# Kernel optimization log

Hardware: AMD Instinct MI355X
Metric: run time of the kernel (lower is better)

## Reference

```python
"""One layer of a hybrid autoregressive decoder trunk.

Parallel token mixers (Griffin-style gated merge):
  - mixer A: Griffin recurrent block (GeLU gate branch x [conv1d(width 4) -> RG-LRU])
  - mixer B: stick-breaking attention (no softmax, no positional encoding, QK-norm)
followed by a dense SwiGLU FFN and a Gemma-3n-style gated per-layer input embedding.

Inputs:
  x : (BATCH, SEQ, D_MODEL) float32 residual stream
  p : (DEPTH, BATCH, SEQ, PLE_DIM) float32 per-layer input embeddings
  plus all learned parameters (leading DEPTH axis).
Output: (BATCH, SEQ, D_MODEL)
"""
import math
import jax, jax.numpy as jnp
from jax import lax
import numpy as np

D_MODEL = 2048
BATCH = 2
SEQ = 4096
DEPTH = 1

PLE_DIM = 256
N_HEADS = 16
HEAD_DIM = 128
D_ATTN = N_HEADS * HEAD_DIM
D_RNN = ((4 * D_MODEL // 3 + 255) // 256) * 256
N_RNN_BLOCKS = 16
RNN_BLOCK = D_RNN // N_RNN_BLOCKS
CONV_WIDTH = 4
LRU_C = 8.0
D_FF = ((8 * D_MODEL + 3 * 256 - 1) // (3 * 256)) * 256
Q_BLOCK = 128
EPS = 1e-6

IN_WIDTHS = (D_RNN, D_RNN, D_ATTN, D_ATTN, D_ATTN, D_MODEL, D_MODEL)
D_IN = sum(IN_WIDTHS)
IN_SPLIT_POINTS = tuple(int(v) for v in np.cumsum(IN_WIDTHS)[:-1])


def rmsnorm(x, g):
    x32 = x.astype(jnp.float32)
    r = x32 * lax.rsqrt(jnp.mean(x32 * x32, axis=-1, keepdims=True) + EPS)
    return (r * g.astype(jnp.float32)).astype(x.dtype)


def causal_depthwise_conv(x, w, b):
    S = x.shape[1]
    xp = jnp.pad(x, ((0, 0), (CONV_WIDTH - 1, 0), (0, 0)))
    y = sum(xp[:, k:k + S, :] * w[k] for k in range(CONV_WIDTH))
    return y + b


def rg_lru(x, w_a, b_a, w_x, b_x, lam):
    B, S, _ = x.shape
    xb = x.reshape(B, S, N_RNN_BLOCKS, RNN_BLOCK)
    r = jax.nn.sigmoid(jnp.einsum('bsnc,ncd->bsnd', xb, w_a).reshape(B, S, D_RNN) + b_a)
    i = jax.nn.sigmoid(jnp.einsum('bsnc,ncd->bsnd', xb, w_x).reshape(B, S, D_RNN) + b_x)
    log_a = (-LRU_C * r.astype(jnp.float32) * jax.nn.softplus(-lam.astype(jnp.float32)))
    a = jnp.exp(log_a)
    u = jnp.sqrt(-jnp.expm1(2.0 * log_a)) * (i * x).astype(jnp.float32)

    def combine(c1, c2):
        a1, b1 = c1
        a2, b2 = c2
        return a1 * a2, a2 * b1 + b2

    _, h = lax.associative_scan(combine, (a, u), axis=1)
    return h.astype(x.dtype)


def head_rmsnorm(x, g):
    x32 = x.astype(jnp.float32)
    r = x32 * lax.rsqrt(jnp.mean(x32 * x32, axis=-1, keepdims=True) + EPS)
    return (r * g.astype(jnp.float32)).astype(x.dtype)


def stick_breaking_attention(q, k, v):
    S = q.shape[2]
    scale = 1.0 / math.sqrt(HEAD_DIM)
    outs = []
    for blk in range(S // Q_BLOCK):
        t0 = blk * Q_BLOCK
        tk = t0 + Q_BLOCK
        qb = q[:, :, t0:tk]
        kb = k[:, :, :tk]
        vb = v[:, :, :tk]
        z = jnp.einsum('bhqd,bhkd->bhqk', qb, kb).astype(jnp.float32) * scale
        q_pos = t0 + jnp.arange(Q_BLOCK)[:, None]
        k_pos = jnp.arange(tk)[None, :]
        causal = k_pos < q_pos
        log_keep = jnp.where(causal, jax.nn.log_sigmoid(-z), 0.0)
        incl = lax.cumsum(log_keep, axis=3, reverse=True)
        excl = jnp.concatenate([incl[..., 1:], jnp.zeros_like(incl[..., :1])], axis=-1)
        w = jnp.where(causal, jnp.exp(jax.nn.log_sigmoid(z) + excl), 0.0)
        outs.append(jnp.einsum('bhqk,bhkd->bhqd', w.astype(vb.dtype), vb))
    return jnp.concatenate(outs, axis=2)


def setup_inputs(seed: int = 0) -> dict:
    key = jax.random.key(seed)
    ks = jax.random.split(key, 24)
    f32 = jnp.float32

    def nrm(k, shape, fan_in):
        return jax.random.normal(k, shape, f32) * (fan_in ** -0.5)

    def gain(k, shape):
        return 1.0 + 0.02 * jax.random.normal(k, shape, f32)

    u = jax.random.uniform(ks[9], (DEPTH, D_RNN), f32, 0.9, 0.999)
    s = u ** (1.0 / LRU_C)
    lru_lambda = jnp.log(s) - jnp.log1p(-s)

    return {
        "x": jax.random.normal(ks[0], (BATCH, SEQ, D_MODEL), f32),
        "p": jax.random.normal(ks[1], (DEPTH, BATCH, SEQ, PLE_DIM), f32),
        "g_mix": gain(ks[2], (DEPTH, D_MODEL)),
        "w_in": nrm(ks[3], (DEPTH, D_MODEL, D_IN), D_MODEL),
        "conv_w": nrm(ks[4], (DEPTH, CONV_WIDTH, D_RNN), CONV_WIDTH),
        "conv_b": 0.02 * jax.random.normal(ks[5], (DEPTH, D_RNN), f32),
        "w_rg_a": nrm(ks[6], (DEPTH, N_RNN_BLOCKS, RNN_BLOCK, RNN_BLOCK), RNN_BLOCK),
        "b_rg_a": 0.02 * jax.random.normal(ks[7], (DEPTH, D_RNN), f32),
        "w_rg_x": nrm(ks[8], (DEPTH, N_RNN_BLOCKS, RNN_BLOCK, RNN_BLOCK), RNN_BLOCK),
        "b_rg_x": 0.02 * jax.random.normal(ks[10], (DEPTH, D_RNN), f32),
        "lru_lambda": lru_lambda,
        "q_gain": gain(ks[11], (DEPTH, HEAD_DIM)),
        "k_gain": gain(ks[12], (DEPTH, HEAD_DIM)),
        "w_rnn_out": nrm(ks[13], (DEPTH, D_RNN, D_MODEL), D_RNN),
        "w_attn_out": nrm(ks[14], (DEPTH, D_ATTN, D_MODEL), D_ATTN),
        "w_o": nrm(ks[15], (DEPTH, D_MODEL, D_MODEL), D_MODEL),
        "g_ffn": gain(ks[16], (DEPTH, D_MODEL)),
        "w_ffn_gu": nrm(ks[17], (DEPTH, D_MODEL, 2 * D_FF), D_MODEL),
        "w_ffn_down": nrm(ks[18], (DEPTH, D_FF, D_MODEL), D_FF),
        "g_ple": gain(ks[19], (DEPTH, D_MODEL)),
        "w_ple_gate": nrm(ks[20], (DEPTH, D_MODEL, D_MODEL), D_MODEL),
        "w_ple_proj": nrm(ks[21], (DEPTH, PLE_DIM, D_MODEL), PLE_DIM),
    }


def reference(x, p, g_mix, w_in, conv_w, conv_b, w_rg_a, b_rg_a, w_rg_x, b_rg_x,
              lru_lambda, q_gain, k_gain, w_rnn_out, w_attn_out, w_o, g_ffn,
              w_ffn_gu, w_ffn_down, g_ple, w_ple_gate, w_ple_proj):
    B, S, _ = x.shape
    for i in range(DEPTH):
        h = rmsnorm(x, g_mix[i])
        proj = h @ w_in[i]
        x_r, g_r, q, k, v, gate_r, gate_a = jnp.split(proj, IN_SPLIT_POINTS, axis=-1)

        xc = causal_depthwise_conv(x_r, conv_w[i], conv_b[i])
        y_r = jax.nn.gelu(g_r) * rg_lru(xc, w_rg_a[i], b_rg_a[i], w_rg_x[i], b_rg_x[i], lru_lambda[i])
        y_r = y_r @ w_rnn_out[i]

        q = head_rmsnorm(q.reshape(B, S, N_HEADS, HEAD_DIM).transpose(0, 2, 1, 3), q_gain[i])
        k = head_rmsnorm(k.reshape(B, S, N_HEADS, HEAD_DIM).transpose(0, 2, 1, 3), k_gain[i])
        v = v.reshape(B, S, N_HEADS, HEAD_DIM).transpose(0, 2, 1, 3)
        o = stick_breaking_attention(q, k, v)
        y_a = o.transpose(0, 2, 1, 3).reshape(B, S, D_ATTN) @ w_attn_out[i]

        mix = jax.nn.sigmoid(gate_r) * y_r + jax.nn.sigmoid(gate_a) * y_a
        x = x + mix @ w_o[i]

        h = rmsnorm(x, g_ffn[i])
        gu = h @ w_ffn_gu[i]
        g, u = jnp.split(gu, 2, axis=-1)
        x = x + (jax.nn.silu(g) * u) @ w_ffn_down[i]

        ple_gate = jax.nn.sigmoid(rmsnorm(x, g_ple[i]) @ w_ple_gate[i])
        x = x + ple_gate * (p[i] @ w_ple_proj[i])
    return x
```

## Files before the change

### kernel.hip

```cpp
#include <hip/hip_runtime.h>
#include <hip/hip_cooperative_groups.h>
#include <cstdio>
#include <cstdint>

typedef unsigned short bf16_t;
typedef float f32x4 __attribute__((ext_vector_type(4)));
typedef unsigned u32x4 __attribute__((ext_vector_type(4)));
typedef unsigned u32x2 __attribute__((ext_vector_type(2)));
typedef short bf16x8 __attribute__((ext_vector_type(8)));
typedef short s16x4 __attribute__((ext_vector_type(4)));
typedef float f32x16 __attribute__((ext_vector_type(16)));
#define LAS __attribute__((address_space(3)))

constexpr int SEQ = 4096, NBATCH = 2, M = NBATCH * SEQ, DM = 2048, DR = 2816, DIN = 15872, DFF = 5632, PLE = 256, NH = 16, HD = 128;
constexpr int NRB = 16, RB = 176, RBP = 192, NCHUNK = 32, CHUNK = 128;
constexpr float EPS = 1e-6f;
constexpr float LOG2E = 1.4426950408889634f, LN2 = 0.6931471805599453f;

constexpr size_t MiB = (size_t)1 << 20;
constexpr size_t WS_WRO = 0, WS_WAO = 11 * MiB, WS_WO = 19 * MiB, WS_WGU = 27 * MiB, WS_WDN = 71 * MiB, WS_WPG = 93 * MiB, WS_WPP = 101 * MiB, WS_WRA = 102 * MiB, WS_WRX = 102 * MiB + 1536 * 1024;
constexpr size_t WS_W1 = 106 * MiB, WS_HB = 168 * MiB, WS_QN = 200 * MiB, WS_KN = 232 * MiB, WS_VV = 264 * MiB, WS_XR = 296 * MiB, WS_GG = 340 * MiB, WS_SGR = 384 * MiB, WS_SGA = 416 * MiB, WS_PB = 448 * MiB, WS_SMALL = 460 * MiB, WS_END = 464 * MiB;
constexpr size_t WS_XC = WS_W1, WS_OB = WS_HB, WS_MIXA = WS_QN, WS_PP = WS_VV, WS_AR = WS_SGA, WS_MIXB = WS_W1, WS_X1B = WS_GG, WS_X2B = WS_GG, WS_ACT = WS_W1;
constexpr size_t SM_SSQ1 = 0, SM_SSQ2 = 32768, SM_SUMM = 65536;

__device__ __forceinline__ float bf2f(bf16_t b) { return __uint_as_float((unsigned)b << 16); }
__device__ __forceinline__ bf16_t f2bf(float f) { unsigned u = __float_as_uint(f); return (bf16_t)((u + 0x7fffu + ((u >> 16) & 1u)) >> 16); }
__device__ __forceinline__ float rbf(float f) { return bf2f(f2bf(f)); }
__device__ __forceinline__ float sigmoidf_(float x) { return __builtin_amdgcn_rcpf(1.0f + __builtin_amdgcn_exp2f(-x * LOG2E)); }
__device__ __forceinline__ float gelu_tanh(float x) { const float y = 0.7978845608028654f * (x + 0.044715f * x * x * x); return x * __builtin_amdgcn_rcpf(1.0f + __builtin_amdgcn_exp2f(-2.0f * LOG2E * y)); }
__device__ __forceinline__ float softplusf_(float z) { return fmaxf(z, 0.f) + LN2 * __builtin_amdgcn_logf(1.0f + __builtin_amdgcn_exp2f(-fabsf(z) * LOG2E)); }
__device__ __forceinline__ float wave_sum(float v) {
#pragma unroll
    for (int o = 1; o < 64; o <<= 1) v += __shfl_xor(v, o);
    return v;
}

__global__ __launch_bounds__(256) void nv_rmsnorm(const float* __restrict__ x, const float* __restrict__ g, bf16_t* __restrict__ out) {
    const int row = blockIdx.x * 4 + (threadIdx.x >> 6), lane = threadIdx.x & 63;
    const float* xr = x + (size_t)row * DM;
    float s = 0.f;
    for (int c = lane; c < DM; c += 64) { const float v = xr[c]; s += v * v; }
    s = wave_sum(s);
    const float rs = 1.0f / sqrtf(s * (1.0f / DM) + EPS);
    for (int c = lane; c < DM; c += 64) out[(size_t)row * DM + c] = f2bf(xr[c] * rs * g[c]);
}
__global__ __launch_bounds__(256) void nv_cvt(const float* __restrict__ in, bf16_t* __restrict__ out, int n) {
    for (int i = blockIdx.x * 256 + threadIdx.x; i < n; i += gridDim.x * 256) out[i] = f2bf(in[i]);
}
__global__ __launch_bounds__(256) void nv_rowssq(const float* __restrict__ x, float* __restrict__ ssq) {
    const int row = blockIdx.x * 4 + (threadIdx.x >> 6), lane = threadIdx.x & 63;
    float s = 0.f;
    for (int c = lane; c < DM; c += 64) { const float v = x[(size_t)row * DM + c]; s += v * v; }
    s = wave_sum(s);
    if (lane == 0) ssq[row] = s;
}

struct NvEpi {
    int mode;
    bf16_t* O; int ldo;
    float* F; int ldf;
    const bf16_t* G; int ldg;
    const float* X;
    const float* P;
    const float* ssq;
    __device__ __forceinline__ void operator()(int m, int n, float a0, float a1) const {
        switch (mode) {
            case 0: O[(size_t)m * ldo + n] = f2bf(a0); break;
            case 1: O[(size_t)m * ldo + n] = f2bf(gelu_tanh(a0)); break;
            case 2: O[(size_t)m * ldo + n] = f2bf(sigmoidf_(a0)); break;
            case 3: F[(size_t)m * ldf + n] = bf2f(G[(size_t)m * ldg + n]) * a0; break;
            case 4: F[(size_t)m * ldf + n] = a0; break;
            case 5: O[(size_t)m * ldo + n] = f2bf(F[(size_t)m * ldf + n] + bf2f(G[(size_t)m * ldg + n]) * a0); break;
            case 6: { const float v = X[(size_t)m * ldf + n] + a0; F[(size_t)m * ldf + n] = v; O[(size_t)m * ldo + n] = f2bf(v); } break;
            case 7: { const float rs = 1.0f / sqrtf(ssq[m] * (1.0f / DM) + EPS); const float g = rs * a0, u = rs * a1; O[(size_t)m * ldo + n] = f2bf(g * sigmoidf_(g) * u); } break;
            case 8: { const float rs = 1.0f / sqrtf(ssq[m] * (1.0f / DM) + EPS); F[(size_t)m * ldf + n] = X[(size_t)m * ldf + n] + sigmoidf_(rs * a0) * P[(size_t)m * ldf + n]; } break;
        }
    }
};
template <int NB>
__global__ __launch_bounds__(256) void nv_gemm(const bf16_t* __restrict__ A, int lda, const float* __restrict__ W0, const float* __restrict__ W1, int ldw, const float* __restrict__ ks, int K, NvEpi epi) {
    __shared__ float As[16][68];
    __shared__ float Bs[NB][16][68];
    const int tid = threadIdx.x, tx = tid & 15, ty = tid >> 4;
    const int m0 = blockIdx.y * 64, n0 = blockIdx.x * 64;
    float acc[NB][4][4];
#pragma unroll
    for (int b = 0; b < NB; ++b)
#pragma unroll
        for (int i = 0; i < 4; ++i)
#pragma unroll
            for (int j = 0; j < 4; ++j) acc[b][i][j] = 0.f;
    for (int k0 = 0; k0 < K; k0 += 16) {
        { const int r = tid >> 2, kk = (tid & 3) * 4; const bf16_t* ap = A + (size_t)(m0 + r) * lda + k0 + kk;
#pragma unroll
          for (int j = 0; j < 4; ++j) As[kk + j][r] = bf2f(ap[j]); }
        { const int kk = tid >> 4, nn = (tid & 15) * 4; const float sc = ks ? ks[k0 + kk] : 1.0f;
          const f32x4 w0 = *(const f32x4*)(W0 + (size_t)(k0 + kk) * ldw + n0 + nn);
#pragma unroll
          for (int j = 0; j < 4; ++j) Bs[0][kk][nn + j] = rbf(w0[j] * sc);
          if (NB == 2) { const f32x4 w1 = *(const f32x4*)(W1 + (size_t)(k0 + kk) * ldw + n0 + nn);
#pragma unroll
              for (int j = 0; j < 4; ++j) Bs[NB - 1][kk][nn + j] = rbf(w1[j] * sc); } }
        __syncthreads();
#pragma unroll
        for (int kk = 0; kk < 16; ++kk) {
            const f32x4 a = *(const f32x4*)&As[kk][ty * 4];
#pragma unroll
            for (int b = 0; b < NB; ++b) { const f32x4 w = *(const f32x4*)&Bs[b][kk][tx * 4];
#pragma unroll
                for (int i = 0; i < 4; ++i)
#pragma unroll
                    for (int j = 0; j < 4; ++j) acc[b][i][j] += a[i] * w[j]; }
        }
        __syncthreads();
    }
#pragma unroll
    for (int i = 0; i < 4; ++i)
#pragma unroll
        for (int j = 0; j < 4; ++j) epi(m0 + ty * 4 + i, n0 + tx * 4 + j, acc[0][i][j], acc[NB - 1][i][j]);
}
__global__ __launch_bounds__(256) void nv_headnorm(bf16_t* __restrict__ q, const float* __restrict__ gain, float extra) {
    const int idx = blockIdx.x * 4 + (threadIdx.x >> 6), lane = threadIdx.x & 63;
    bf16_t* p = q + (size_t)idx * HD;
    const float a = bf2f(p[lane]), b = bf2f(p[lane + 64]);
    const float s = wave_sum(a * a + b * b);
    const float rs = 1.0f / sqrtf(s * (1.0f / HD) + EPS) * extra;
    p[lane] = f2bf(a * rs * gain[lane]); p[lane + 64] = f2bf(b * rs * gain[lane + 64]);
}
__global__ __launch_bounds__(256) void nv_conv(const bf16_t* __restrict__ xr, const float* __restrict__ cw, const float* __restrict__ cb, bf16_t* __restrict__ xc) {
    const size_t total = (size_t)M * DR;
    for (size_t i = (size_t)blockIdx.x * 256 + threadIdx.x; i < total; i += (size_t)gridDim.x * 256) {
        const int m = (int)(i / DR), c = (int)(i % DR), s = m & (SEQ - 1);
        float acc = cb[c];
#pragma unroll
        for (int j = 0; j < 4; ++j) { const int sj = s - 3 + j; if (sj >= 0) acc += cw[j * DR + c] * bf2f(xr[(size_t)(m - 3 + j) * DR + c]); }
        xc[i] = f2bf(acc);
    }
}
__global__ __launch_bounds__(256) void nv_attn(const bf16_t* __restrict__ qn, const bf16_t* __restrict__ kn, const bf16_t* __restrict__ vv, bf16_t* __restrict__ ob) {
    const int gw = blockIdx.x * 4 + (threadIdx.x >> 6), lane = threadIdx.x & 63;
    const int t = gw & (SEQ - 1), h = (gw >> 12) & 15, b = gw >> 16;
    const size_t rowb = (size_t)b * SEQ;
    const bf16_t* qp = qn + (rowb + t) * DM + h * HD;
    const float q0 = bf2f(qp[lane]), q1 = bf2f(qp[lane + 64]);
    float o0 = 0.f, o1 = 0.f, R = 0.f;
    for (int s = t - 1; s >= 0; --s) {
        const bf16_t* kp = kn + (rowb + s) * DM + h * HD;
        const float z = wave_sum(q0 * bf2f(kp[lane]) + q1 * bf2f(kp[lane + 64]));
        const float sp = softplusf_(z);
        const float w = __builtin_amdgcn_exp2f((z - sp + R) * LOG2E);
        const bf16_t* vp = vv + (rowb + s) * DM + h * HD;
        const float wb = rbf(w);
        o0 += wb * bf2f(vp[lane]); o1 += wb * bf2f(vp[lane + 64]);
        R -= sp;
        if (R < -88.0f) break;
    }
    bf16_t* op = ob + (rowb + t) * DM + h * HD;
    op[lane] = f2bf(o0); op[lane + 64] = f2bf(o1);
}
__global__ __launch_bounds__(192) void nv_rnn(const bf16_t* __restrict__ xc, const bf16_t* __restrict__ gg, const float* __restrict__ wa, const float* __restrict__ ba, const float* __restrict__ wx, const float* __restrict__ bx,
                                              const float* __restrict__ lam, bf16_t* __restrict__ ar) {
    __shared__ float xs[RB];
    const int b = blockIdx.x >> 4, n = blockIdx.x & 15, d = threadIdx.x;
    const bool act = d < RB;
    const int ch = n * RB + (act ? d : 0);
    const float* wap = wa + (size_t)n * RB * RB + (act ? d : 0);
    const float* wxp = wx + (size_t)n * RB * RB + (act ? d : 0);
    const float bav = ba[ch], bxv = bx[ch];
    const float l = lam[ch];
    const float cl = 8.0f * (fmaxf(-l, 0.f) + log1pf(expf(-fabsf(l))));
    float h = 0.f;
    for (int s = 0; s < SEQ; ++s) {
        const size_t m = (size_t)b * SEQ + s;
        __syncthreads();
        if (act) xs[d] = bf2f(xc[m * DR + n * RB + d]);
        __syncthreads();
        float sa = 0.f, sx = 0.f;
        for (int c = 0; c < RB; ++c) { const float xv = xs[c]; sa += xv * rbf(wap[(size_t)c * RB]); sx += xv * rbf(wxp[(size_t)c * RB]); }
        const float r = sigmoidf_(sa + bav), ig = sigmoidf_(sx + bxv);
        const float la = -cl * r;
        const float a = expf(la);
        const float u = sqrtf(-expm1f(2.0f * la)) * (ig * xs[act ? d : 0]);
        h = a * h + u;
        if (act) ar[m * DR + ch] = f2bf(bf2f(gg[m * DR + ch]) * h);
    }
}

#define ONE_LAUNCH 1
#define FASTMASK 2047
namespace pg8 {
#define PG8_LAS __attribute__((address_space(3)))
typedef unsigned short bf16_t;
typedef short bf16x8 __attribute__((ext_vector_type(8)));
typedef float f32x4 __attribute__((ext_vector_type(4)));
typedef unsigned u32x4 __attribute__((ext_vector_type(4)));
constexpr int BM = 256, BK = 64, HALF = 128, HTB = HALF * BK * 2  , STAGE_BYTES = 8 * HTB, NXCD = 8, WGM = 8;

__host__ __device__ __forceinline__ int lds_byte(int r, int c) { const int st = (r >> 4) * 2 + (c >> 5), rr = r & 15, cc = c & 31, ob = rr * 64 + cc * 2; return st * 1024 + (ob ^ (((ob >> 9) & 1) << 5)); }
__host__ __device__ __forceinline__ void stage_rc(int b, int& R, int& C) { const int st = b / 1024, sb = b % 1024, swz = sb ^ (((sb >> 9) & 1) << 5); R = (st >> 1) * 16 + swz / 64; C = (st & 1) * 32 + (swz % 64) / 2; }
__host__ __device__ __forceinline__ int perm32(int rho) { const int n = rho >> 4, i = rho & 15; return 8 * (i >> 2) + 4 * n + (i & 3); }

struct Unit { int pm, pn; };
struct Gemm { const bf16_t* A; const bf16_t* Bt; int M, N, K; };

struct StaticOrder {
    int nM, nN, nwg, G, c;
    __host__ __device__ void init(int M, int N, int G_, int c_) { nM = M / BM; nN = N / BM; nwg = nM * nN; G = G_; c = c_; }
    __host__ __device__ bool next(int i, Unit& u) const {
        const long L = (long)i * G + c; if (L >= nwg) return false;
        int wgid = (int)L; { const int q = nwg / NXCD, r = nwg % NXCD, xcd = wgid % NXCD, off = wgid / NXCD; wgid = (xcd < r ? xcd * (q + 1) : r * (q + 1) + (xcd - r) * q) + off; }
        const int nig = WGM * nN, gid = wgid / nig, fm = gid * WGM, gsz = (nM - fm) < WGM ? (nM - fm) : WGM;
        u.pm = fm + ((wgid % nig) % gsz); u.pn = (wgid % nig) / gsz; return true;
    }
    __device__ __forceinline__ void a_ready(const Unit&) const {}
    __device__ __forceinline__ void done(const Unit&) const {}
};


__device__ __forceinline__ unsigned cvt_pk_bf16(float lo, float hi) { unsigned r; asm volatile("v_cvt_pk_bf16_f32 %0, %1, %2" : "=v"(r) : "v"(lo), "v"(hi)); return r; }
__device__ __forceinline__ float bflo(unsigned w) { return __uint_as_float(w << 16); }
__device__ __forceinline__ float bfhi(unsigned w) { return __uint_as_float(w & 0xffff0000u); }
__device__ __forceinline__ float sig_(float x) { return __builtin_amdgcn_rcpf(1.0f + __builtin_amdgcn_exp2f(-x * 1.4426950408889634f)); }
__device__ __forceinline__ float gelu_t(float x) { const float y = 0.7978845608028654f * (x + 0.044715f * x * x * x); return x * __builtin_amdgcn_rcpf(1.0f + __builtin_amdgcn_exp2f(-2.0f * 1.4426950408889634f * y)); }
__device__ __forceinline__ u32x4 pack8(const f32x4& v0, const f32x4& v1) { u32x4 w; w.x = cvt_pk_bf16(v0[0], v0[1]); w.y = cvt_pk_bf16(v0[2], v0[3]); w.z = cvt_pk_bf16(v1[0], v1[1]); w.w = cvt_pk_bf16(v1[2], v1[3]); return w; }

struct Epi1 {
    static constexpr bool PERM = true, AFTER_DRAIN = false;
    bf16_t *xr, *gg, *qn, *kn, *vv, *sgr, *sga; const float *qgain, *kgain; PG8_LAS float* xch;
    __device__ __forceinline__ void operator()(const f32x4 (&acc)[2][2][4][2], const Unit& u, int wr, int wc, int fr, int fq) const {
        const int pn = u.pn;
        int kind, ld, colt; bf16_t* base;
        if (pn < 11) { kind = 0; base = xr; ld = 2816; colt = pn * 256; }
        else if (pn < 22) { kind = 1; base = gg; ld = 2816; colt = (pn - 11) * 256; }
        else if (pn < 30) { kind = 2; base = qn; ld = 2048; colt = (pn - 22) * 256; }
        else if (pn < 38) { kind = 3; base = kn; ld = 2048; colt = (pn - 30) * 256; }
        else if (pn < 46) { kind = 0; base = vv; ld = 2048; colt = (pn - 38) * 256; }
        else if (pn < 54) { kind = 4; base = sgr; ld = 2048; colt = (pn - 46) * 256; }
        else { kind = 4; base = sga; ld = 2048; colt = (pn - 54) * 256; }
        float rst[2][4][2]; f32x4 gv[2];
#pragma unroll
        for (int ai = 0; ai < 2; ++ai)
#pragma unroll
            for (int m = 0; m < 4; ++m) { rst[ai][m][0] = 1.f; rst[ai][m][1] = 1.f; }
        gv[0] = (f32x4){1.f, 1.f, 1.f, 1.f}; gv[1] = gv[0];
        if (kind == 2 || kind == 3) {
#pragma unroll
            for (int ai = 0; ai < 2; ++ai)
#pragma unroll
                for (int m = 0; m < 4; ++m)
#pragma unroll
                    for (int bj = 0; bj < 2; ++bj) { const f32x4 a = acc[ai][bj][m][0], b = acc[ai][bj][m][1];
                        float s = (a[0] * a[0] + a[1] * a[1]) + (a[2] * a[2] + a[3] * a[3]) + (b[0] * b[0] + b[1] * b[1]) + (b[2] * b[2] + b[3] * b[3]);
                        s += __shfl_xor(s, 16); s += __shfl_xor(s, 32);
                        if (fq == 0) xch[((ai * HALF + wr * 64 + m * 16 + fr) * 2 + bj) * 4 + wc] = s; }
            asm volatile("s_waitcnt lgkmcnt(0)" ::: "memory"); __builtin_amdgcn_s_barrier(); asm volatile("" ::: "memory");
            const float extra = kind == 2 ? 0.08838834764831845f : 1.0f;
#pragma unroll
            for (int ai = 0; ai < 2; ++ai)
#pragma unroll
                for (int m = 0; m < 4; ++m)
#pragma unroll
                    for (int bj = 0; bj < 2; ++bj) { const f32x4 t = *(const PG8_LAS f32x4*)&xch[((ai * HALF + wr * 64 + m * 16 + fr) * 2 + bj) * 4];
                        rst[ai][m][bj] = extra * __builtin_amdgcn_rsqf(((t[0] + t[1]) + (t[2] + t[3])) * (1.0f / 128.0f) + 1e-6f); }
            const float* gp = (kind == 2 ? qgain : kgain) + wc * 32 + 8 * fq; gv[0] = *(const f32x4*)gp; gv[1] = *(const f32x4*)(gp + 4);
        }
        bf16_t* rowp = base + (size_t)(u.pm * BM + wr * 64 + fr) * ld + colt + wc * 32 + 8 * fq;
        const size_t step16 = (size_t)16 * ld;
#pragma unroll
        for (int ai = 0; ai < 2; ++ai) {
#pragma unroll
            for (int m = 0; m < 4; ++m) {
#pragma unroll
                for (int bj = 0; bj < 2; ++bj) { f32x4 v0 = acc[ai][bj][m][0], v1 = acc[ai][bj][m][1];
                    if (kind == 1) {
#pragma unroll
                        for (int j = 0; j < 4; ++j) { v0[j] = gelu_t(v0[j]); v1[j] = gelu_t(v1[j]); } }
                    else if (kind == 4) {
#pragma unroll
                        for (int j = 0; j < 4; ++j) { v0[j] = sig_(v0[j]); v1[j] = sig_(v1[j]); } }
                    else { v0 = v0 * rst[ai][m][bj] * gv[0]; v1 = v1 * rst[ai][m][bj] * gv[1]; }
                    *(u32x4*)(rowp + bj * HALF) = pack8(v0, v1); }
                rowp += step16;
                __builtin_amdgcn_sched_barrier(0); }
            rowp += step16 * 4; }
    }
};
struct EpiMixA {
    static constexpr bool PERM = false, AFTER_DRAIN = false;
    float* F; const bf16_t* G; int ld;
    __device__ __forceinline__ void operator()(const f32x4 (&acc)[2][2][4][2], const Unit& u, int wr, int wc, int fr, int fq) const {
        const int row0 = u.pm * BM + wr * 64 + fr, col0 = u.pn * BM + wc * 32 + 4 * fq;
#pragma unroll
        for (int ai = 0; ai < 2; ++ai)
#pragma unroll
            for (int m = 0; m < 4; ++m) { const size_t off = (size_t)(row0 + ai * HALF + m * 16) * ld + col0;
#pragma unroll
                for (int bj = 0; bj < 2; ++bj)
#pragma unroll
                    for (int n = 0; n < 2; ++n) { const size_t o = off + bj * HALF + n * 16; f32x4 v = acc[ai][bj][m][n];
                        if (G) { const u32x2 g = *(const u32x2*)(G + o); v = v * (f32x4){bflo(g.x), bfhi(g.x), bflo(g.y), bfhi(g.y)}; }
                        *(f32x4*)(F + o) = v; } }
    }
};
struct EpiMixB {
    static constexpr bool PERM = true, AFTER_DRAIN = false;
    bf16_t* O; const float* F; const bf16_t* G; int ld;
    __device__ __forceinline__ void operator()(const f32x4 (&acc)[2][2][4][2], const Unit& u, int wr, int wc, int fr, int fq) const {
        const int row0 = u.pm * BM + wr * 64 + fr, col0 = u.pn * BM + wc * 32 + 8 * fq;
#pragma unroll
        for (int ai = 0; ai < 2; ++ai)
#pragma unroll
            for (int m = 0; m < 4; ++m) { const size_t off = (size_t)(row0 + ai * HALF + m * 16) * ld + col0;
#pragma unroll
                for (int bj = 0; bj < 2; ++bj) { const size_t o = off + bj * HALF;
                    const f32x4 f0 = *(const f32x4*)(F + o), f1 = *(const f32x4*)(F + o + 4); const u32x4 g = *(const u32x4*)(G + o);
                    const f32x4 v0 = f0 + acc[ai][bj][m][0] * (f32x4){bflo(g.x), bfhi(g.x), bflo(g.y), bfhi(g.y)};
                    const f32x4 v1 = f1 + acc[ai][bj][m][1] * (f32x4){bflo(g.z), bfhi(g.z), bflo(g.w), bfhi(g.w)};
                    *(u32x4*)(O + o) = pack8(v0, v1); } }
    }
};
struct EpiRes {
    static constexpr bool PERM = false, AFTER_DRAIN = false;
    const float* X; float* Fout; bf16_t* O; float* ssq; int ld;
    __device__ __forceinline__ void operator()(const f32x4 (&acc)[2][2][4][2], const Unit& u, int wr, int wc, int fr, int fq) const {
        const int row0 = u.pm * BM + wr * 64 + fr, col0 = u.pn * BM + wc * 32 + 4 * fq;
#pragma unroll
        for (int ai = 0; ai < 2; ++ai)
#pragma unroll
            for (int m = 0; m < 4; ++m) { const int row = row0 + ai * HALF + m * 16; const size_t off = (size_t)row * ld + col0; float s = 0.f;
#pragma unroll
                for (int bj = 0; bj < 2; ++bj)
#pragma unroll
                    for (int n = 0; n < 2; ++n) { const size_t o = off + bj * HALF + n * 16; const f32x4 v = *(const f32x4*)(X + o) + acc[ai][bj][m][n];
                        *(f32x4*)(Fout + o) = v; u32x2 w; w.x = cvt_pk_bf16(v[0], v[1]); w.y = cvt_pk_bf16(v[2], v[3]); *(u32x2*)(O + o) = w;
                        s += (v[0] * v[0] + v[1] * v[1]) + (v[2] * v[2] + v[3] * v[3]); }
                s += __shfl_xor(s, 16); s += __shfl_xor(s, 32);
                if (fq == 0) unsafeAtomicAdd(ssq + row, s); }
    }
};
struct EpiFfn {
    static constexpr bool PERM = true, AFTER_DRAIN = false;
    bf16_t* O; const float* ssq; int ldo;
    __device__ __forceinline__ void operator()(const f32x4 (&acc)[2][2][4][2], const Unit& u, int wr, int wc, int fr, int fq) const {
        const int row0 = u.pm * BM + wr * 64 + fr, col0 = u.pn * HALF + wc * 32 + 8 * fq;
#pragma unroll
        for (int ai = 0; ai < 2; ++ai)
#pragma unroll
            for (int m = 0; m < 4; ++m) { const int row = row0 + ai * HALF + m * 16; const float rs = __builtin_amdgcn_rsqf(ssq[row] * (1.0f / 2048.0f) + 1e-6f);
                f32x4 v[2];
#pragma unroll
                for (int n = 0; n < 2; ++n)
#pragma unroll
                    for (int j = 0; j < 4; ++j) { const float g = rs * acc[ai][0][m][n][j], uu = rs * acc[ai][1][m][n][j]; v[n][j] = g * sig_(g) * uu; }
                *(u32x4*)(O + (size_t)row * ldo + col0) = pack8(v[0], v[1]); }
    }
};
struct EpiPle {
    static constexpr bool PERM = false, AFTER_DRAIN = false;
    const float* X; const float* P; float* out; const float* ssq; int ld;
    __device__ __forceinline__ void operator()(const f32x4 (&acc)[2][2][4][2], const Unit& u, int wr, int wc, int fr, int fq) const {
        const int row0 = u.pm * BM + wr * 64 + fr, col0 = u.pn * BM + wc * 32 + 4 * fq;
#pragma unroll
        for (int ai = 0; ai < 2; ++ai)
#pragma unroll
            for (int m = 0; m < 4; ++m) { const int row = row0 + ai * HALF + m * 16; const size_t off = (size_t)row * ld + col0; const float rs = __builtin_amdgcn_rsqf(ssq[row] * (1.0f / 2048.0f) + 1e-6f);
#pragma unroll
                for (int bj = 0; bj < 2; ++bj)
#pragma unroll
                    for (int n = 0; n < 2; ++n) { const size_t o = off + bj * HALF + n * 16; const f32x4 xv = *(const f32x4*)(X + o), pv = *(const f32x4*)(P + o); f32x4 r;
#pragma unroll
                        for (int j = 0; j < 4; ++j) r[j] = xv[j] + sig_(rs * acc[ai][bj][m][n][j]) * pv[j];
                        *(f32x4*)(out + o) = r; } }
    }
};
template <class Epi, class Sched, bool ALIGN_EPI = false, bool SP2 = false>
__device__ __forceinline__ void gemm_phase(PG8_LAS unsigned char* lds, const Gemm g, const Sched& S, const Epi& E) {
    const int tid = threadIdx.x, wid = __builtin_amdgcn_readfirstlane(tid >> 6), lane = tid & 63, wr = wid >> 2, wc = wid & 3, fr = lane & 15, fq = lane >> 4;
    const int K = g.K, nt = K / BK;
    unsigned voffA[2], voffB[2];
#pragma unroll
    for (int i = 0; i < 2; ++i) { int R, C; stage_rc(tid * 16 + i * 8192, R, C); const int Rb = Epi::PERM ? ((R & ~31) + perm32(R & 31)) : R;
        voffA[i] = (unsigned)(R * K + C) * 2u; voffB[i] = (unsigned)(Rb * K + C) * 2u; }
    const size_t kstep = (size_t)(BK * 2);
    const size_t hstep = (size_t)HALF * K * 2;
    const size_t tstep = 2 * hstep;
    const unsigned ldsw = (unsigned)wid * 1024u;
    const int aoff = lds_byte(wr * 64 + fr, fq * 8), boff = lds_byte(wc * 32 + fr, fq * 8);
#define PG8_SA(b, h) (((b) * 2 + (h)) * HTB)
#define PG8_SB(b, h) ((4 + (b) * 2 + (h)) * HTB)
#define PG8_STAGE(bufoff, gbase, voff) do { _Pragma("unroll") for (int _i = 0; _i < 2; ++_i) \
        __builtin_amdgcn_global_load_lds((const unsigned*)((const char*)(gbase) + (voff)[_i]), (PG8_LAS unsigned*)(lds + (bufoff) + ldsw + _i * 8192), 16, 0, 0); } while (0)
#define PG8_LDA(dst, b, h) do { _Pragma("unroll") for (int m = 0; m < 4; ++m) _Pragma("unroll") for (int k = 0; k < 2; ++k) dst[m][k] = *(const PG8_LAS bf16x8*)(lds + PG8_SA(b, h) + aoff + m * 2048 + k * 1024); } while (0)
#define PG8_LDB(dst, b, h) do { _Pragma("unroll") for (int n = 0; n < 2; ++n) _Pragma("unroll") for (int k = 0; k < 2; ++k) dst[n][k] = *(const PG8_LAS bf16x8*)(lds + PG8_SB(b, h) + boff + n * 2048 + k * 1024); } while (0)
#define PG8_MMA(ai, bj, At, Bt) do { __builtin_amdgcn_s_setprio(1); _Pragma("unroll") for (int m = 0; m < 4; ++m) _Pragma("unroll") for (int n = 0; n < 2; ++n) _Pragma("unroll") for (int k = 0; k < 2; ++k) \
        acc[ai][bj][m][n] = __builtin_amdgcn_mfma_f32_16x16x32_bf16(Bt[n][k], At[m][k], acc[ai][bj][m][n], 0, 0, 0); __builtin_amdgcn_s_setprio(0); } while (0)
#define PG8_WAIT_V(n) asm volatile("s_waitcnt vmcnt(" #n ")" ::: "memory")
#define PG8_WAIT_L(n) asm volatile("s_waitcnt lgkmcnt(" #n ")" ::: "memory")
#define PG8_BAR __builtin_amdgcn_s_barrier()
#define PG8_SCHED __builtin_amdgcn_sched_barrier(0)
    Unit cur, nxt; int ui = 0;
    if (!S.next(0, cur)) return;
    f32x4 acc[2][2][4][2];
#pragma unroll
    for (int a = 0; a < 2; ++a)
#pragma unroll
        for (int b = 0; b < 2; ++b)
#pragma unroll
            for (int m = 0; m < 4; ++m)
#pragma unroll
                for (int n = 0; n < 2; ++n) acc[a][b][m][n] = (f32x4){0.f, 0.f, 0.f, 0.f};
    bf16x8 At[4][2], B0[2][2], B1[2][2];
    const char* cA = (const char*)g.A + (size_t)cur.pm * tstep; const char* cB = (const char*)g.Bt + (size_t)cur.pn * tstep;
    S.a_ready(cur);
    if constexpr (SP2) {
        PG8_STAGE(PG8_SB(0, 0), cB, voffB); PG8_STAGE(PG8_SB(0, 1), cB + hstep, voffB); PG8_STAGE(PG8_SA(0, 0), cA, voffA); PG8_STAGE(PG8_SA(0, 1), cA + hstep, voffA);
        if (wr == 1) PG8_BAR;
        PG8_WAIT_V(2); PG8_BAR;
        PG8_STAGE(PG8_SB(1, 0), cB + kstep, voffB); PG8_STAGE(PG8_SA(1, 0), cA + kstep, voffA); PG8_STAGE(PG8_SB(1, 1), cB + hstep + kstep, voffB);
        PG8_WAIT_V(6); PG8_BAR;
    } else {
        PG8_STAGE(PG8_SB(0, 0), cB, voffB); PG8_STAGE(PG8_SA(0, 0), cA, voffA); PG8_STAGE(PG8_SB(0, 1), cB + hstep, voffB); PG8_STAGE(PG8_SA(0, 1), cA + hstep, voffA);
        if (wr == 1) PG8_BAR;
        PG8_WAIT_V(4); PG8_BAR;
        PG8_STAGE(PG8_SB(1, 0), cB + kstep, voffB); PG8_STAGE(PG8_SA(1, 0), cA + kstep, voffA); PG8_STAGE(PG8_SB(1, 1), cB + hstep + kstep, voffB);
        PG8_WAIT_V(6); PG8_BAR;
    }
    for (;;) {
        const bool has_next = S.next(ui + 1, nxt);
        const char* nA = has_next ? (const char*)g.A + (size_t)nxt.pm * tstep : cA; const char* nB = has_next ? (const char*)g.Bt + (size_t)nxt.pn * tstep : cB;
        for (int t = 0; t < nt; t += 2) {
            const bool last = (t == nt - 2);
            const char* a1 = cA + (size_t)(t + 1) * kstep;
            const char* a2 = last ? nA : cA + (size_t)(t + 2) * kstep; const char* b2 = last ? nB : cB + (size_t)(t + 2) * kstep;
            const char* a3 = a2 + kstep; const char* b3 = b2 + kstep;
            if (last && has_next) S.a_ready(nxt);
            if constexpr (SP2) {
            PG8_LDB(B0, 0, 0); PG8_LDB(B1, 0, 1); PG8_SCHED; PG8_LDA(At, 0, 0); PG8_STAGE(PG8_SA(1, 1), a1 + hstep, voffA);
            PG8_WAIT_V(8); PG8_WAIT_L(0); PG8_BAR; PG8_MMA(0, 0, At, B0); PG8_MMA(0, 1, At, B1); PG8_BAR; PG8_SCHED;
            PG8_LDA(At, 0, 1); PG8_STAGE(PG8_SB(0, 0), b2, voffB); PG8_STAGE(PG8_SB(0, 1), b2 + hstep, voffB); PG8_STAGE(PG8_SA(0, 0), a2, voffA);
            PG8_WAIT_V(8); PG8_WAIT_L(0); PG8_BAR; PG8_MMA(1, 0, At, B0); PG8_MMA(1, 1, At, B1); PG8_BAR; PG8_SCHED;
            PG8_LDB(B0, 1, 0); PG8_LDB(B1, 1, 1); PG8_SCHED; PG8_LDA(At, 1, 0); PG8_STAGE(PG8_SA(0, 1), a2 + hstep, voffA);
            PG8_WAIT_V(8); PG8_WAIT_L(0); PG8_BAR; PG8_MMA(0, 0, At, B0); PG8_MMA(0, 1, At, B1); PG8_BAR; PG8_SCHED;
            PG8_LDA(At, 1, 1); PG8_STAGE(PG8_SB(1, 0), b3, voffB); PG8_STAGE(PG8_SB(1, 1), b3 + hstep, voffB); PG8_STAGE(PG8_SA(1, 0), a3, voffA);
            PG8_WAIT_V(8); PG8_WAIT_L(0); PG8_BAR; PG8_MMA(1, 0, At, B0); PG8_MMA(1, 1, At, B1); PG8_BAR; PG8_SCHED;
            } else {
            PG8_LDB(B0, 0, 0); PG8_SCHED; PG8_LDA(At, 0, 0); PG8_STAGE(PG8_SA(1, 1), a1 + hstep, voffA);
            PG8_WAIT_L(8); PG8_BAR; PG8_WAIT_L(0); PG8_MMA(0, 0, At, B0); PG8_BAR; PG8_SCHED;
            PG8_LDB(B1, 0, 1); PG8_STAGE(PG8_SB(0, 0), b2, voffB);
            PG8_BAR; PG8_WAIT_L(0); PG8_MMA(0, 1, At, B1); PG8_BAR;
            PG8_LDA(At, 0, 1); PG8_STAGE(PG8_SA(0, 0), a2, voffA);
            PG8_BAR; PG8_WAIT_L(0); PG8_MMA(1, 0, At, B0); PG8_BAR; PG8_SCHED;
            PG8_STAGE(PG8_SB(0, 1), b2 + hstep, voffB);
            PG8_WAIT_V(6); PG8_BAR; PG8_MMA(1, 1, At, B1); PG8_BAR;
            PG8_LDB(B0, 1, 0); PG8_SCHED; PG8_LDA(At, 1, 0); PG8_STAGE(PG8_SA(0, 1), a2 + hstep, voffA);
            PG8_WAIT_L(8); PG8_BAR; PG8_WAIT_L(0); PG8_MMA(0, 0, At, B0); PG8_BAR; PG8_SCHED;
            PG8_LDB(B1, 1, 1); PG8_STAGE(PG8_SB(1, 0), b3, voffB);
            PG8_BAR; PG8_WAIT_L(0); PG8_MMA(0, 1, At, B1); PG8_BAR;
            PG8_LDA(At, 1, 1); PG8_STAGE(PG8_SA(1, 0), a3, voffA);
            PG8_BAR; PG8_WAIT_L(0); PG8_MMA(1, 0, At, B0); PG8_BAR; PG8_SCHED;
            PG8_STAGE(PG8_SB(1, 1), b3 + hstep, voffB);
            PG8_WAIT_V(6); PG8_BAR; PG8_MMA(1, 1, At, B1); PG8_BAR;
            }
        }
        if constexpr (ALIGN_EPI) { if (wr == 0) PG8_BAR; }
        if constexpr (!Epi::AFTER_DRAIN) { E(acc, cur, wr, wc, fr, fq); S.done(cur); }
        if (!has_next) break;
#pragma unroll
        for (int a = 0; a < 2; ++a)
#pragma unroll
            for (int b = 0; b < 2; ++b)
#pragma unroll
                for (int m = 0; m < 4; ++m)
#pragma unroll
                    for (int n = 0; n < 2; ++n) acc[a][b][m][n] = (f32x4){0.f, 0.f, 0.f, 0.f};
        cur = nxt; cA = nA; cB = nB; ++ui;
        if constexpr (ALIGN_EPI) { if (wr == 1) PG8_BAR; }
    }
    PG8_WAIT_V(0);
    if constexpr (!ALIGN_EPI) { if (wr == 0) PG8_BAR; }
    PG8_BAR;
    if constexpr (Epi::AFTER_DRAIN) { E.fused(acc, cur, wr, wc, fr, fq, lds, wid, lane); S.done(cur); }
#undef PG8_SA
#undef PG8_SB
#undef PG8_STAGE
#undef PG8_LDA
#undef PG8_LDB
#undef PG8_MMA
#undef PG8_WAIT_V
#undef PG8_WAIT_L
#undef PG8_BAR
#undef PG8_SCHED
}
}

#ifndef ONLYP
#define ONLYP -1
#endif
constexpr int ONLY = ONLYP;
#define PHON(k) (ONLY < 0 || ONLY == (k))
constexpr int NWAVES = 8, NTHREADS = NWAVES * 64;
constexpr int RING_BYTES = 131072, XCH_OFF = RING_BYTES, XCH_BYTES = 8192, LDS_BYTES = 147456;
static_assert(XCH_OFF + XCH_BYTES <= LDS_BYTES, "LDS map");
constexpr int VST_PITCH = 320, VST_BYTES = 32 * VST_PITCH;
static_assert(NWAVES * VST_BYTES <= RING_BYTES, "attention scratch");

enum { F_P0 = 1, F_G1 = 2, F_CONV = 4, F_ATTN = 8, F_RNN = 16, F_YA = 32, F_YR = 64, F_WO = 128, F_FFU = 256, F_FFD = 512, F_PLE = 1024, F_ALL = 2047 };

struct Args {
    const float *x, *p, *g_mix, *w_in, *conv_w, *conv_b, *w_rg_a, *b_rg_a, *w_rg_x, *b_rg_x, *lam, *q_gain, *k_gain, *w_rnn_out, *w_attn_out, *w_o, *g_ffn, *w_gu, *w_dn, *g_ple, *w_pg, *w_pp;
    float* out; unsigned char* ws; int ph_lo, ph_hi, mask, pad;
};

__device__ __forceinline__ int crow(int reg, int h) { return (reg & 3) + 8 * (reg >> 2) + 4 * h; }
#define MFMA32(a, b, c) __builtin_amdgcn_mfma_f32_32x32x16_bf16((a), (b), (c), 0, 0, 0)
__device__ __forceinline__ unsigned pk2(float lo, float hi) { return (unsigned)f2bf(lo) | ((unsigned)f2bf(hi) << 16); }

__device__ __forceinline__ void p0_transpose_item(const float* __restrict__ W, int ldw, int Kdim, bf16_t* __restrict__ WT, int orow0, const float* __restrict__ ks, LAS float* scr, int k0, int n0, int lane) {
#pragma unroll 8
    for (int i = 0; i < 32; ++i) { const int kk = 2 * i + (lane >> 5); float v = W[(size_t)(k0 + kk) * ldw + n0 + (lane & 31)]; if (ks) v *= ks[k0 + kk]; scr[kk * 33 + (lane & 31)] = v; }
    asm volatile("s_waitcnt lgkmcnt(0)" ::: "memory");
    const int c = lane & 7;
#pragma unroll
    for (int j = 0; j < 4; ++j) { const int n = (lane >> 3) + 8 * j; const LAS float* s = scr + (8 * c) * 33 + n;
        u32x4 o; o.x = pk2(s[0 * 33], s[1 * 33]); o.y = pk2(s[2 * 33], s[3 * 33]); o.z = pk2(s[4 * 33], s[5 * 33]); o.w = pk2(s[6 * 33], s[7 * 33]);
        *(u32x4*)(WT + (size_t)(orow0 + n) * Kdim + k0 + 8 * c) = o; }
    asm volatile("s_waitcnt lgkmcnt(0)" ::: "memory");
}
__device__ __forceinline__ void p0_prologue(const Args& a, LAS unsigned char* lds, int gw, int ngw, int lane, int gtid, int ngt) {
    unsigned char* ws = a.ws;
    LAS float* scr = (LAS float*)(lds + (threadIdx.x >> 6) * 16384);
    constexpr int I1 = (DM / 64) * (DIN / 32), I2 = (DR / 64) * (DM / 32), I3 = (DM / 64) * (DM / 32), I5 = (DM / 64) * (2 * DFF / 32), I6 = (DFF / 64) * (DM / 32), I8 = (PLE / 64) * (DM / 32);
    constexpr int NIT = I1 + I2 + I3 + I3 + I5 + I6 + I3 + I8;
    for (int it = gw; it < NIT; it += ngw) {
        int r = it;
        if (r < I1) { const int nb = DIN / 32; p0_transpose_item(a.w_in, DIN, DM, (bf16_t*)(ws + WS_W1), 32 * (r % nb), nullptr, scr, 64 * (r / nb), 32 * (r % nb), lane); continue; } r -= I1;
        if (r < I2) { const int nb = DM / 32; p0_transpose_item(a.w_rnn_out, DM, DR, (bf16_t*)(ws + WS_WRO), 32 * (r % nb), nullptr, scr, 64 * (r / nb), 32 * (r % nb), lane); continue; } r -= I2;
        if (r < I3) { const int nb = DM / 32; p0_transpose_item(a.w_attn_out, DM, DM, (bf16_t*)(ws + WS_WAO), 32 * (r % nb), nullptr, scr, 64 * (r / nb), 32 * (r % nb), lane); continue; } r -= I3;
        if (r < I3) { const int nb = DM / 32; p0_transpose_item(a.w_o, DM, DM, (bf16_t*)(ws + WS_WO), 32 * (r % nb), nullptr, scr, 64 * (r / nb), 32 * (r % nb), lane); continue; } r -= I3;
        if (r < I5) { const int nb = 2 * DFF / 32; const int n0 = 32 * (r % nb); const int isu = n0 >= DFF ? 1 : 0; const int j0 = n0 - isu * DFF; const int orow = (j0 >> 7) * 256 + isu * 128 + (j0 & 127);
                      p0_transpose_item(a.w_gu, 2 * DFF, DM, (bf16_t*)(ws + WS_WGU), orow, a.g_ffn, scr, 64 * (r / nb), n0, lane); continue; } r -= I5;
        if (r < I6) { const int nb = DM / 32; p0_transpose_item(a.w_dn, DM, DFF, (bf16_t*)(ws + WS_WDN), 32 * (r % nb), nullptr, scr, 64 * (r / nb), 32 * (r % nb), lane); continue; } r -= I6;
        if (r < I3) { const int nb = DM / 32; p0_transpose_item(a.w_pg, DM, DM, (bf16_t*)(ws + WS_WPG), 32 * (r % nb), a.g_ple, scr, 64 * (r / nb), 32 * (r % nb), lane); continue; } r -= I3;
        { const int nb = DM / 32; p0_transpose_item(a.w_pp, DM, PLE, (bf16_t*)(ws + WS_WPP), 32 * (r % nb), nullptr, scr, 64 * (r / nb), 32 * (r % nb), lane); }
    }
    bf16_t* hb = (bf16_t*)(ws + WS_HB);
    for (int m = gw; m < M; m += ngw) {
        const f32x4* xr = (const f32x4*)(a.x + (size_t)m * DM) + lane; const f32x4* gr = (const f32x4*)a.g_mix + lane;
        f32x4 v[8]; float s = 0.f;
#pragma unroll
        for (int j = 0; j < 8; ++j) { v[j] = xr[64 * j]; s += (v[j][0] * v[j][0] + v[j][1] * v[j][1]) + (v[j][2] * v[j][2] + v[j][3] * v[j][3]); }
        const float rs = 1.0f / sqrtf(wave_sum(s) * (1.0f / DM) + EPS);
        u32x2* o8 = (u32x2*)(hb + (size_t)m * DM) + lane;
#pragma unroll
        for (int j = 0; j < 8; ++j) { const f32x4 g = gr[64 * j]; u32x2 w; w.x = pk2(v[j][0] * rs * g[0], v[j][1] * rs * g[1]); w.y = pk2(v[j][2] * rs * g[2], v[j][3] * rs * g[3]); o8[64 * j] = w; }
    }
    { const f32x4* pp = (const f32x4*)a.p; u32x2* po = (u32x2*)(ws + WS_PB);
      for (int i = gtid; i < M * PLE / 4; i += ngt) { const f32x4 v = pp[i]; u32x2 w; w.x = pk2(v[0], v[1]); w.y = pk2(v[2], v[3]); po[i] = w; } }
    { bf16_t* wra = (bf16_t*)(ws + WS_WRA); bf16_t* wrx = (bf16_t*)(ws + WS_WRX);
      for (int i = gtid; i < NRB * RB * RBP; i += ngt) { const int c = i % RBP, d = (i / RBP) % RB, n = i / (RBP * RB);
          const size_t src = ((size_t)n * RB + (c < RB ? c : 0)) * RB + d;
          wra[i] = c < RB ? f2bf(a.w_rg_a[src]) : (bf16_t)0; wrx[i] = c < RB ? f2bf(a.w_rg_x[src]) : (bf16_t)0; } }
    { float* z = (float*)(ws + WS_SMALL); for (int i = gtid; i < 2 * M; i += ngt) z[i] = 0.f; }
}

__device__ __forceinline__ void conv_phase(const Args& a, int gtid, int ngt) {
    const bf16_t* xr = (const bf16_t*)(a.ws + WS_XR); bf16_t* xc = (bf16_t*)(a.ws + WS_XC);
    constexpr int NCG = DR / 8;
    for (int it = gtid; it < (M / 8) * NCG; it += ngt) {
        const int cg = it % NCG, rg = it / NCG, c0 = cg * 8, m0 = rg * 8;
        f32x4 w[4][2]; f32x4 bb[2];
#pragma unroll
        for (int j = 0; j < 4; ++j) { w[j][0] = *(const f32x4*)(a.conv_w + (size_t)j * DR + c0); w[j][1] = *(const f32x4*)(a.conv_w + (size_t)j * DR + c0 + 4); }
        bb[0] = *(const f32x4*)(a.conv_b + c0); bb[1] = *(const f32x4*)(a.conv_b + c0 + 4);
        f32x4 win[3][2];
        const bool first = (m0 & (SEQ - 1)) == 0;
#pragma unroll
        for (int j = 0; j < 3; ++j) {
            if (first) { win[j][0] = (f32x4){0.f, 0.f, 0.f, 0.f}; win[j][1] = win[j][0]; }
            else { const u32x4 t = *(const u32x4*)(xr + (size_t)(m0 - 3 + j) * DR + c0); win[j][0] = (f32x4){pg8::bflo(t.x), pg8::bfhi(t.x), pg8::bflo(t.y), pg8::bfhi(t.y)}; win[j][1] = (f32x4){pg8::bflo(t.z), pg8::bfhi(t.z), pg8::bflo(t.w), pg8::bfhi(t.w)}; } }
#pragma unroll
        for (int i = 0; i < 8; ++i) {
            const u32x4 t = *(const u32x4*)(xr + (size_t)(m0 + i) * DR + c0);
            const f32x4 c0v = (f32x4){pg8::bflo(t.x), pg8::bfhi(t.x), pg8::bflo(t.y), pg8::bfhi(t.y)}, c1v = (f32x4){pg8::bflo(t.z), pg8::bfhi(t.z), pg8::bflo(t.w), pg8::bfhi(t.w)};
            const f32x4 y0 = bb[0] + w[0][0] * win[0][0] + w[1][0] * win[1][0] + w[2][0] * win[2][0] + w[3][0] * c0v;
            const f32x4 y1 = bb[1] + w[0][1] * win[0][1] + w[1][1] * win[1][1] + w[2][1] * win[2][1] + w[3][1] * c1v;
            *(u32x4*)(xc + (size_t)(m0 + i) * DR + c0) = pg8::pack8(y0, y1);
            win[0][0] = win[1][0]; win[0][1] = win[1][1]; win[1][0] = win[2][0]; win[1][1] = win[2][1]; win[2][0] = c0v; win[2][1] = c1v;
        }
    }
}

typedef short v4i16_t __attribute__((ext_vector_type(4)));
__device__ __forceinline__ s16x4 vtr(const LAS unsigned char* p) { return __builtin_bit_cast(s16x4, __builtin_amdgcn_ds_read_tr16_b64_v4i16((LAS v4i16_t*)p)); }
__device__ __forceinline__ void attn_unit(int b, int hh, int qb, const bf16_t* __restrict__ qn, const bf16_t* __restrict__ kn, const bf16_t* __restrict__ vv, bf16_t* __restrict__ ob, LAS unsigned char* vst, int lane) {
    const int r = lane & 31, h = lane >> 5;
    const size_t rowb = (size_t)b * SEQ;
    const int q0 = qb * 32;
    bf16x8 qf[8];
    { const bf16_t* qp = qn + (rowb + q0 + r) * DM + hh * HD + 8 * h;
#pragma unroll
      for (int ks = 0; ks < 8; ++ks) qf[ks] = *(const bf16x8*)(qp + 16 * ks); }
    f32x16 o[4];
#pragma unroll
    for (int d = 0; d < 4; ++d)
#pragma unroll
        for (int i = 0; i < 16; ++i) o[d][i] = 0.f;
    float R = 0.f;
    const int vrow = lane >> 4, vch = lane & 15;
    const int i16 = lane & 15, tq = i16 >> 2, tp = i16 & 3, blk = (lane >> 4) & 1;
    const LAS unsigned char* trb = vst + (4 * h + tq) * VST_PITCH + (16 * blk + 4 * tp) * 2;
    for (int kb = qb; kb >= 0; --kb) {
        const int k0 = kb * 32;
        bf16x8 kf[8];
        { const bf16_t* kp = kn + (rowb + k0 + r) * DM + hh * HD + 8 * h;
#pragma unroll
          for (int ks = 0; ks < 8; ++ks) kf[ks] = *(const bf16x8*)(kp + 16 * ks); }
        u32x4 vt[8];
        { const bf16_t* vp = vv + (rowb + k0 + vrow) * DM + hh * HD + 8 * vch;
#pragma unroll
          for (int i = 0; i < 8; ++i) vt[i] = *(const u32x4*)(vp + (size_t)(4 * i) * DM); }
#pragma unroll
        for (int i = 0; i < 8; ++i) *(LAS u32x4*)(vst + (vrow + 4 * i) * VST_PITCH + 16 * vch) = vt[i];
        f32x16 x;
#pragma unroll
        for (int i = 0; i < 16; ++i) x[i] = 0.f;
#pragma unroll
        for (int ks = 0; ks < 8; ++ks) x = MFMA32(kf[ks], qf[ks], x);
        const bool diag = (kb == qb);
        float lk[16], zz[16];
#pragma unroll
        for (int i = 0; i < 16; ++i) { const float z = x[i]; const bool valid = !diag || crow(i, h) < r; lk[i] = valid ? -softplusf_(z) : 0.f; zz[i] = valid ? z : -1e30f; }
        float I[16], T[4], To[4];
#pragma unroll
        for (int g = 0; g < 4; ++g) { I[4 * g + 3] = lk[4 * g + 3]; I[4 * g + 2] = I[4 * g + 3] + lk[4 * g + 2]; I[4 * g + 1] = I[4 * g + 2] + lk[4 * g + 1]; I[4 * g] = I[4 * g + 1] + lk[4 * g]; T[g] = I[4 * g]; }
#pragma unroll
        for (int g = 0; g < 4; ++g) To[g] = __shfl_xor(T[g], 32);
        const float U0 = T[0] + To[0], U1 = T[1] + To[1], U2 = T[2] + To[2], U3 = T[3] + To[3];
        float C[4]; C[3] = 0.f; C[2] = U3; C[1] = U3 + U2; C[0] = C[1] + U1;
        const float tot = C[0] + U0;
        float w[16];
#pragma unroll
        for (int g = 0; g < 4; ++g) { const float off = C[g] + (h == 0 ? To[g] : 0.f) + R;
#pragma unroll
            for (int j = 0; j < 4; ++j) w[4 * g + j] = __builtin_amdgcn_exp2f((zz[4 * g + j] + I[4 * g + j] + off) * LOG2E); }
        R += tot;
        bf16x8 xs[2];
#pragma unroll
        for (int s = 0; s < 2; ++s) { u32x4 pw; pw.x = pk2(w[8 * s], w[8 * s + 1]); pw.y = pk2(w[8 * s + 2], w[8 * s + 3]); pw.z = pk2(w[8 * s + 4], w[8 * s + 5]); pw.w = pk2(w[8 * s + 6], w[8 * s + 7]); xs[s] = __builtin_bit_cast(bf16x8, pw); }
#pragma unroll
        for (int db = 0; db < 4; ++db)
#pragma unroll
            for (int s = 0; s < 2; ++s) {
                const s16x4 lo = vtr(trb + (16 * s) * VST_PITCH + db * 64), hi = vtr(trb + (16 * s + 8) * VST_PITCH + db * 64);
                const bf16x8 vf = __builtin_shufflevector(lo, hi, 0, 1, 2, 3, 4, 5, 6, 7);
                o[db] = MFMA32(vf, xs[s], o[db]);
            }
        if (__all(R < -88.0f)) break;
    }
    bf16_t* op = ob + (rowb + q0 + r) * DM + hh * HD + 4 * h;
#pragma unroll
    for (int db = 0; db < 4; ++db)
#pragma unroll
        for (int g = 0; g < 4; ++g) { u32x2 wv; wv.x = pk2(o[db][4 * g], o[db][4 * g + 1]); wv.y = pk2(o[db][4 * g + 2], o[db][4 * g + 3]); *(u32x2*)(op + 32 * db + 8 * g) = wv; }
}

template <bool PASSB>
__device__ __forceinline__ void rnn_unit(int b, int n, int ct, int c, const Args& a, int lane) {
    const bf16_t* xc = (const bf16_t*)(a.ws + WS_XC); const bf16_t* gg = (const bf16_t*)(a.ws + WS_GG); bf16_t* ar = (bf16_t*)(a.ws + WS_AR);
    const bf16_t* wra = (const bf16_t*)(a.ws + WS_WRA); const bf16_t* wrx = (const bf16_t*)(a.ws + WS_WRX); float* summ = (float*)(a.ws + WS_SMALL + SM_SUMM);
    const int r = lane & 31, h = lane >> 5;
    const int chl = ct * 32 + r; const bool chv = chl < RB; const int chc = chv ? chl : RB - 1; const int ch = n * RB + chc;
    bf16x8 wa[11], wx[11];
    { const bf16_t* pa = wra + (size_t)(n * RB + chc) * RBP + 8 * h; const bf16_t* px = wrx + (size_t)(n * RB + chc) * RBP + 8 * h;
#pragma unroll
      for (int ks = 0; ks < 11; ++ks) { wa[ks] = *(const bf16x8*)(pa + 16 * ks); wx[ks] = *(const bf16x8*)(px + 16 * ks); } }
    const float bav = a.b_rg_a[ch], bxv = a.b_rg_x[ch]; const float l = a.lam[ch];
    const float cl = 8.0f * (fmaxf(-l, 0.f) + log1pf(expf(-fabsf(l))));
    float hc = 0.f, Pc = 1.f;
    if (PASSB) { for (int cp = 0; cp < c; ++cp) { const float* sp = summ + ((size_t)(b * NCHUNK + cp) * DR + ch) * 2; hc = sp[0] * hc + sp[1]; } }
    for (int tt = 0; tt < 4; ++tt) {
        const size_t m0 = (size_t)b * SEQ + c * CHUNK + tt * 32;
        f32x16 aa, ax;
#pragma unroll
        for (int i = 0; i < 16; ++i) { aa[i] = 0.f; ax[i] = 0.f; }
        { const bf16_t* ap = xc + (m0 + r) * DR + n * RB + 8 * h;
#pragma unroll
          for (int ks = 0; ks < 11; ++ks) { const bf16x8 af = *(const bf16x8*)(ap + 16 * ks); aa = MFMA32(af, wa[ks], aa); ax = MFMA32(af, wx[ks], ax); } }
        float av[16], uv[16];
#pragma unroll
        for (int i = 0; i < 16; ++i) { const size_t tok = m0 + crow(i, h); const float xv = bf2f(xc[tok * DR + ch]);
            const float rg = sigmoidf_(aa[i] + bav), ig = sigmoidf_(ax[i] + bxv); const float la = -cl * rg; av[i] = __builtin_amdgcn_exp2f(la * LOG2E);
            const float t2 = 2.0f * la;
            const float om = t2 > -0.3f ? -t2 * (1.0f + t2 * (0.5f + t2 * (0.16666667f + t2 * (0.041666667f + t2 * 0.0083333333f)))) : 1.0f - __builtin_amdgcn_exp2f(t2 * LOG2E);
            uv[i] = sqrtf(om) * (ig * xv); }
        float pc[16], hl[16], Pg[4], Hg[4], Pgo[4], Hgo[4];
#pragma unroll
        for (int g = 0; g < 4; ++g) { float P = 1.f, H = 0.f;
#pragma unroll
            for (int j = 0; j < 4; ++j) { H = av[4 * g + j] * H + uv[4 * g + j]; P = P * av[4 * g + j]; pc[4 * g + j] = P; hl[4 * g + j] = H; }
            Pg[g] = P; Hg[g] = H; }
#pragma unroll
        for (int g = 0; g < 4; ++g) { Pgo[g] = __shfl_xor(Pg[g], 32); Hgo[g] = __shfl_xor(Hg[g], 32); }
        float cur = hc, cin[4];
#pragma unroll
        for (int g = 0; g < 4; ++g) { const float P0 = h == 0 ? Pg[g] : Pgo[g], H0 = h == 0 ? Hg[g] : Hgo[g], P1 = h == 0 ? Pgo[g] : Pg[g], H1 = h == 0 ? Hgo[g] : Hg[g];
            const float c0 = cur; cur = P0 * cur + H0; const float c1 = cur; cur = P1 * cur + H1; cin[g] = h == 0 ? c0 : c1; Pc *= P0 * P1; }
        hc = cur;
        if (PASSB) {
#pragma unroll
            for (int i = 0; i < 16; ++i) { const size_t tok = m0 + crow(i, h); const float hv = hl[i] + pc[i] * cin[i >> 2]; const float y = bf2f(gg[tok * DR + ch]) * hv; if (chv) ar[tok * DR + ch] = f2bf(y); } }
    }
    if (!PASSB && chv && h == 0) { float* sp = summ + ((size_t)(b * NCHUNK + c) * DR + ch) * 2; sp[0] = Pc; sp[1] = hc; }
}

namespace cg = cooperative_groups;
__global__ void __launch_bounds__(NTHREADS, 2) fwd(Args a) {
    extern __shared__ __attribute__((aligned(16))) unsigned char lds_raw[];
    LAS unsigned char* lds = (LAS unsigned char*)lds_raw;
    const int tid = threadIdx.x, lane = tid & 63, wave = __builtin_amdgcn_readfirstlane(tid >> 6);
    const int G = gridDim.x, bx = blockIdx.x;
    const int gw = bx * NWAVES + wave, ngw = G * NWAVES, gtid = bx * NTHREADS + tid, ngt = G * NTHREADS;
    unsigned char* ws = a.ws;
    const int lo = a.ph_lo, hi = a.ph_hi, mask = a.mask;
#define IN(k) (lo <= (k) && (k) < hi)
#define SEAM(k) do { if (IN(k) && IN((k) + 1)) cg::this_grid().sync(); } while (0)
    bf16_t* hb = (bf16_t*)(ws + WS_HB); bf16_t* qn = (bf16_t*)(ws + WS_QN); bf16_t* kn = (bf16_t*)(ws + WS_KN); bf16_t* vv = (bf16_t*)(ws + WS_VV); bf16_t* xr = (bf16_t*)(ws + WS_XR);
    bf16_t* gg = (bf16_t*)(ws + WS_GG); bf16_t* sgr = (bf16_t*)(ws + WS_SGR); bf16_t* sga = (bf16_t*)(ws + WS_SGA); bf16_t* pb = (bf16_t*)(ws + WS_PB);
    bf16_t* ob = (bf16_t*)(ws + WS_OB); float* mixa = (float*)(ws + WS_MIXA); float* Pp = (float*)(ws + WS_PP); bf16_t* ar = (bf16_t*)(ws + WS_AR); bf16_t* mixb = (bf16_t*)(ws + WS_MIXB);
    bf16_t* x1b = (bf16_t*)(ws + WS_X1B); bf16_t* x2b = (bf16_t*)(ws + WS_X2B); bf16_t* act = (bf16_t*)(ws + WS_ACT);
    float* ssq1 = (float*)(ws + WS_SMALL + SM_SSQ1); float* ssq2 = (float*)(ws + WS_SMALL + SM_SSQ2);

#ifndef NO_P0
    if (IN(0)) { if (mask & F_P0) p0_prologue(a, lds, gw, ngw, lane, gtid, ngt); }
#endif
    SEAM(0);
    if (PHON(1) && IN(1) && (mask & F_G1)) {
        pg8::Gemm g{hb, (const bf16_t*)(ws + WS_W1), M, DIN, DM}; pg8::StaticOrder S; S.init(M, DIN, G, bx);
        pg8::Epi1 E{xr, gg, qn, kn, vv, sgr, sga, a.q_gain, a.k_gain, (LAS float*)(lds + XCH_OFF)};
        pg8::gemm_phase<pg8::Epi1, pg8::StaticOrder, true, true>(lds, g, S, E);
    }
    SEAM(1);
    if (IN(2)) {
#ifndef NO_CONV
        if (mask & F_CONV) conv_phase(a, gtid, ngt);
#endif
#ifndef NO_ATTN
        if (mask & F_ATTN) { LAS unsigned char* vst = lds + wave * VST_BYTES;
            for (int u = gw; u < NBATCH * NH * (SEQ / 32); u += ngw) attn_unit(u >> 11, (u >> 7) & 15, u & 127, qn, kn, vv, ob, vst, lane); }
#endif
    }
    SEAM(2);
    if (IN(3)) {
#ifndef NO_RNNA
        if (mask & F_RNN) { for (int u = gw; u < NBATCH * NRB * 6 * NCHUNK; u += ngw) { const int nct = u >> 6; rnn_unit<false>((u >> 5) & 1, nct / 6, nct % 6, u & 31, a, lane); } }
#endif
        if (PHON(3) && (mask & F_YA)) {
            __syncthreads();
            { pg8::Gemm g{ob, (const bf16_t*)(ws + WS_WAO), M, DM, DM}; pg8::StaticOrder S; S.init(M, DM, G, bx); pg8::EpiMixA E{mixa, sga, DM};
              pg8::gemm_phase<pg8::EpiMixA, pg8::StaticOrder, true, true>(lds, g, S, E); }
            { pg8::Gemm g{pb, (const bf16_t*)(ws + WS_WPP), M, DM, PLE}; pg8::StaticOrder S; S.init(M, DM, G, bx); pg8::EpiMixA E{Pp, nullptr, DM};
              pg8::gemm_phase<pg8::EpiMixA, pg8::StaticOrder, true, true>(lds, g, S, E); }
        }
    }
    SEAM(3);
#ifndef NO_RNNB
    if (IN(4) && (mask & F_RNN)) { for (int u = gw; u < NBATCH * NRB * 6 * NCHUNK; u += ngw) { const int nct = u >> 6; rnn_unit<true>((u >> 5) & 1, nct / 6, nct % 6, u & 31, a, lane); } }
#endif
    SEAM(4);
    if (PHON(5) && IN(5) && (mask & F_YR)) { pg8::Gemm g{ar, (const bf16_t*)(ws + WS_WRO), M, DM, DR}; pg8::StaticOrder S; S.init(M, DM, G, bx); pg8::EpiMixB E{mixb, mixa, sgr, DM};
        pg8::gemm_phase<pg8::EpiMixB, pg8::StaticOrder, true, true>(lds, g, S, E); }
    SEAM(5);
    if (PHON(6) && IN(6) && (mask & F_WO)) { pg8::Gemm g{mixb, (const bf16_t*)(ws + WS_WO), M, DM, DM}; pg8::StaticOrder S; S.init(M, DM, G, bx); pg8::EpiRes E{a.x, a.out, x1b, ssq1, DM};
        pg8::gemm_phase<pg8::EpiRes, pg8::StaticOrder, true, true>(lds, g, S, E); }
    SEAM(6);
    if (PHON(7) && IN(7) && (mask & F_FFU)) { pg8::Gemm g{x1b, (const bf16_t*)(ws + WS_WGU), M, 2 * DFF, DM}; pg8::StaticOrder S; S.init(M, 2 * DFF, G, bx); pg8::EpiFfn E{act, ssq1, DFF};
        pg8::gemm_phase<pg8::EpiFfn, pg8::StaticOrder, true, true>(lds, g, S, E); }
    SEAM(7);
    if (PHON(8) && IN(8) && (mask & F_FFD)) { pg8::Gemm g{act, (const bf16_t*)(ws + WS_WDN), M, DM, DFF}; pg8::StaticOrder S; S.init(M, DM, G, bx); pg8::EpiRes E{a.out, a.out, x2b, ssq2, DM};
        pg8::gemm_phase<pg8::EpiRes, pg8::StaticOrder, true, true>(lds, g, S, E); }
    SEAM(8);
    if (PHON(9) && IN(9) && (mask & F_PLE)) { pg8::Gemm g{x2b, (const bf16_t*)(ws + WS_WPG), M, DM, DM}; pg8::StaticOrder S; S.init(M, DM, G, bx); pg8::EpiPle E{a.out, Pp, a.out, ssq2, DM};
        pg8::gemm_phase<pg8::EpiPle, pg8::StaticOrder, true, true>(lds, g, S, E); }
#undef IN
#undef SEAM
}

#ifndef FASTMASK
#define FASTMASK F_ALL
#endif
#ifndef ONE_LAUNCH
#define ONE_LAUNCH 1
#endif
extern "C" void kernel_launch(void* const* d_in, const int* in_sizes, int n_in, void* d_out, int out_size, void* d_ws, size_t ws_size, hipStream_t stream) {
    if (n_in != 22 || out_size != M * DM || ws_size < WS_END) { fprintf(stderr, "kernel_launch: unexpected sizes n_in %d out %d ws %zu\n", n_in, out_size, ws_size); return; }
    const float* x = (const float*)d_in[0]; const float* p = (const float*)d_in[1]; const float* g_mix = (const float*)d_in[2]; const float* w_in = (const float*)d_in[3];
    const float* conv_w = (const float*)d_in[4]; const float* conv_b = (const float*)d_in[5]; const float* w_rg_a = (const float*)d_in[6]; const float* b_rg_a = (const float*)d_in[7];
    const float* w_rg_x = (const float*)d_in[8]; const float* b_rg_x = (const float*)d_in[9]; const float* lam = (const float*)d_in[10]; const float* q_gain = (const float*)d_in[11];
    const float* k_gain = (const float*)d_in[12]; const float* w_rnn_out = (const float*)d_in[13]; const float* w_attn_out = (const float*)d_in[14]; const float* w_o = (const float*)d_in[15];
    const float* g_ffn = (const float*)d_in[16]; const float* w_gu = (const float*)d_in[17]; const float* w_dn = (const float*)d_in[18]; const float* g_ple = (const float*)d_in[19];
    const float* w_pg = (const float*)d_in[20]; const float* w_pp = (const float*)d_in[21];
    float* out = (float*)d_out; unsigned char* ws = (unsigned char*)d_ws;
    bf16_t* hb = (bf16_t*)(ws + WS_HB); bf16_t* qn = (bf16_t*)(ws + WS_QN); bf16_t* kn = (bf16_t*)(ws + WS_KN); bf16_t* vv = (bf16_t*)(ws + WS_VV); bf16_t* xr = (bf16_t*)(ws + WS_XR);
    bf16_t* gg = (bf16_t*)(ws + WS_GG); bf16_t* sgr = (bf16_t*)(ws + WS_SGR); bf16_t* sga = (bf16_t*)(ws + WS_SGA); bf16_t* pb = (bf16_t*)(ws + WS_PB); bf16_t* xc = (bf16_t*)(ws + WS_XC);
    bf16_t* ob = (bf16_t*)(ws + WS_OB); float* mixa = (float*)(ws + WS_MIXA); float* Pp = (float*)(ws + WS_PP); bf16_t* ar = (bf16_t*)(ws + WS_AR); bf16_t* mixb = (bf16_t*)(ws + WS_MIXB);
    bf16_t* x1b = (bf16_t*)(ws + WS_X1B); bf16_t* x2b = (bf16_t*)(ws + WS_X2B); bf16_t* act = (bf16_t*)(ws + WS_ACT);
    float* ssq1 = (float*)(ws + WS_SMALL + SM_SSQ1); float* ssq2 = (float*)(ws + WS_SMALL + SM_SSQ2);

    static int grid = 0;
    if (grid == 0) {
        int dev = 0, cus = 0, per_cu = 0;
        if (hipGetDevice(&dev) != hipSuccess || hipDeviceGetAttribute(&cus, hipDeviceAttributeMultiprocessorCount, dev) != hipSuccess) { fprintf(stderr, "kernel_launch: device query failed\n"); grid = -1; return; }
        if (hipFuncSetAttribute((const void*)fwd, hipFuncAttributeMaxDynamicSharedMemorySize, LDS_BYTES) != hipSuccess) { fprintf(stderr, "kernel_launch: hipFuncSetAttribute failed\n"); grid = -1; return; }
        if (hipOccupancyMaxActiveBlocksPerMultiprocessor(&per_cu, (const void*)fwd, NTHREADS, LDS_BYTES) != hipSuccess || per_cu < 1) { fprintf(stderr, "kernel_launch: occupancy query says %d blocks per CU\n", per_cu); (void)hipGetLastError(); grid = -1; return; }
        grid = cus;
    }
    if (grid < 0) return;
    Args a{};
    a.x = x; a.p = p; a.g_mix = g_mix; a.w_in = w_in; a.conv_w = conv_w; a.conv_b = conv_b; a.w_rg_a = w_rg_a; a.b_rg_a = b_rg_a; a.w_rg_x = w_rg_x; a.b_rg_x = b_rg_x; a.lam = lam;
    a.q_gain = q_gain; a.k_gain = k_gain; a.w_rnn_out = w_rnn_out; a.w_attn_out = w_attn_out; a.w_o = w_o; a.g_ffn = g_ffn; a.w_gu = w_gu; a.w_dn = w_dn; a.g_ple = g_ple; a.w_pg = w_pg; a.w_pp = w_pp;
    a.out = out; a.ws = ws;
#if ONE_LAUNCH
    a.ph_lo = 0; a.ph_hi = 10; a.mask = F_ALL;
    void* kargs[] = {&a};
    hipError_t e = hipLaunchCooperativeKernel((const void*)fwd, dim3(grid), dim3(NTHREADS), kargs, LDS_BYTES, stream);
    if (e != hipSuccess) fprintf(stderr, "kernel_launch: cooperative launch failed: %s (grid %d)\n", hipGetErrorString(e), grid);
#else
    constexpr int FM = FASTMASK;
    auto fast = [&](int ph, int mask) { if (!mask) return; a.ph_lo = ph; a.ph_hi = ph + 1; a.mask = mask; hipLaunchKernelGGL(fwd, dim3(grid), dim3(NTHREADS), LDS_BYTES, stream, a); };
    auto gemm1 = [&](const bf16_t* A, int lda, const float* W, int ldw, int wcol, const float* ks, int K, int N, NvEpi e) {
        nv_gemm<1><<<dim3(N / 64, M / 64), 256, 0, stream>>>(A, lda, W + wcol, nullptr, ldw, ks, K, e); };
    NvEpi e{};
    fast(0, F_P0);
    if (!(FM & F_P0)) { nv_rmsnorm<<<M / 4, 256, 0, stream>>>(x, g_mix, hb); nv_cvt<<<2048, 256, 0, stream>>>(p, pb, M * PLE); }
    if (FM & F_G1) fast(1, F_G1);
    else {
        e = NvEpi{}; e.mode = 0; e.O = xr; e.ldo = DR; gemm1(hb, DM, w_in, DIN, 0, nullptr, DM, DR, e);
        e = NvEpi{}; e.mode = 1; e.O = gg; e.ldo = DR; gemm1(hb, DM, w_in, DIN, DR, nullptr, DM, DR, e);
        e = NvEpi{}; e.mode = 0; e.O = qn; e.ldo = DM; gemm1(hb, DM, w_in, DIN, 2 * DR, nullptr, DM, DM, e);
        e = NvEpi{}; e.mode = 0; e.O = kn; e.ldo = DM; gemm1(hb, DM, w_in, DIN, 2 * DR + DM, nullptr, DM, DM, e);
        e = NvEpi{}; e.mode = 0; e.O = vv; e.ldo = DM; gemm1(hb, DM, w_in, DIN, 2 * DR + 2 * DM, nullptr, DM, DM, e);
        e = NvEpi{}; e.mode = 2; e.O = sgr; e.ldo = DM; gemm1(hb, DM, w_in, DIN, 2 * DR + 3 * DM, nullptr, DM, DM, e);
        e = NvEpi{}; e.mode = 2; e.O = sga; e.ldo = DM; gemm1(hb, DM, w_in, DIN, 2 * DR + 4 * DM, nullptr, DM, DM, e);
        nv_headnorm<<<M * NH / 4, 256, 0, stream>>>(qn, q_gain, 0.08838834764831845f);
        nv_headnorm<<<M * NH / 4, 256, 0, stream>>>(kn, k_gain, 1.0f);
    }
    fast(2, FM & (F_CONV | F_ATTN));
    if (!(FM & F_CONV)) nv_conv<<<4096, 256, 0, stream>>>(xr, conv_w, conv_b, xc);
    if (!(FM & F_ATTN)) nv_attn<<<NBATCH * NH * SEQ / 4, 256, 0, stream>>>(qn, kn, vv, ob);
    fast(3, FM & (F_RNN | F_YA));
    if (!(FM & F_YA)) {
        e = NvEpi{}; e.mode = 3; e.F = mixa; e.ldf = DM; e.G = sga; e.ldg = DM; gemm1(ob, DM, w_attn_out, DM, 0, nullptr, DM, DM, e);
        e = NvEpi{}; e.mode = 4; e.F = Pp; e.ldf = DM; gemm1(pb, PLE, w_pp, DM, 0, nullptr, PLE, DM, e);
    }
    if (FM & F_RNN) fast(4, F_RNN);
    else nv_rnn<<<NBATCH * NRB, 192, 0, stream>>>(xc, gg, w_rg_a, b_rg_a, w_rg_x, b_rg_x, lam, ar);
    if (FM & F_YR) fast(5, F_YR);
    else { e = NvEpi{}; e.mode = 5; e.O = mixb; e.ldo = DM; e.F = mixa; e.ldf = DM; e.G = sgr; e.ldg = DM; gemm1(ar, DR, w_rnn_out, DM, 0, nullptr, DR, DM, e); }
    if (FM & F_WO) fast(6, F_WO);
    else { e = NvEpi{}; e.mode = 6; e.O = x1b; e.ldo = DM; e.F = out; e.ldf = DM; e.X = x; gemm1(mixb, DM, w_o, DM, 0, nullptr, DM, DM, e); nv_rowssq<<<M / 4, 256, 0, stream>>>(out, ssq1); }
    if (FM & F_FFU) fast(7, F_FFU);
    else { e = NvEpi{}; e.mode = 7; e.O = act; e.ldo = DFF; e.ssq = ssq1; nv_gemm<2><<<dim3(DFF / 64, M / 64), 256, 0, stream>>>(x1b, DM, w_gu, w_gu + DFF, 2 * DFF, g_ffn, DM, e); }
    if (FM & F_FFD) fast(8, F_FFD);
    else { e = NvEpi{}; e.mode = 6; e.O = x2b; e.ldo = DM; e.F = out; e.ldf = DM; e.X = out; gemm1(act, DFF, w_dn, DM, 0, nullptr, DFF, DM, e); nv_rowssq<<<M / 4, 256, 0, stream>>>(out, ssq2); }
    if (FM & F_PLE) fast(9, F_PLE);
    else { e = NvEpi{}; e.mode = 8; e.F = out; e.ldf = DM; e.X = out; e.P = Pp; e.ssq = ssq2; gemm1(x2b, DM, w_pg, DM, 0, g_ple, DM, DM, e); }
#endif
}
```

Measured before the change: 1.986 ms.

## Add hierarchical XCD grid barrier, batch epilogue loads, specialize Epi1 loops

Phase seams after the first now use a custom two-level barrier: blocks sync within their XCD, then one leader per XCD meets at a global counter. This replaces the cooperative-groups grid sync and needs a control region zeroed by a memset before each launch. The epilogues (MixA, MixB, Res, Ffn, Ple) issue all their global loads before computing, and Epi1 gets one unrolled loop per output kind instead of branching per element. Profiling hooks (KREP/EREP/DUPMASK/HDUP) that repeat phases are also added but default to off.

```diff
diff --git a/kernel.hip b/kernel.hip
--- a/kernel.hip
+++ b/kernel.hip
@@ -226,7 +226,7 @@
 
 struct Epi1 {
     static constexpr bool PERM = true, AFTER_DRAIN = false;
-    bf16_t *xr, *gg, *qn, *kn, *vv, *sgr, *sga; const float *qgain, *kgain; PG8_LAS float* xch;
+    bf16_t *xr, *gg, *qn, *kn, *vv, *sgr, *sga; const float *qgain, *kgain; PG8_LAS float* xch; float kscale;
     __device__ __forceinline__ void operator()(const f32x4 (&acc)[2][2][4][2], const Unit& u, int wr, int wc, int fr, int fq) const {
         const int pn = u.pn;
         int kind, ld, colt; bf16_t* base;
@@ -249,7 +249,7 @@
 #pragma unroll
                 for (int m = 0; m < 4; ++m)
 #pragma unroll
-                    for (int bj = 0; bj < 2; ++bj) { const f32x4 a = acc[ai][bj][m][0], b = acc[ai][bj][m][1];
+                    for (int bj = 0; bj < 2; ++bj) { const f32x4 a = acc[ai][bj][m][0] * kscale, b = acc[ai][bj][m][1] * kscale;
                         float s = (a[0] * a[0] + a[1] * a[1]) + (a[2] * a[2] + a[3] * a[3]) + (b[0] * b[0] + b[1] * b[1]) + (b[2] * b[2] + b[3] * b[3]);
                         s += __shfl_xor(s, 16); s += __shfl_xor(s, 32);
                         if (fq == 0) xch[((ai * HALF + wr * 64 + m * 16 + fr) * 2 + bj) * 4 + wc] = s; }
@@ -266,23 +266,14 @@
         }
         bf16_t* rowp = base + (size_t)(u.pm * BM + wr * 64 + fr) * ld + colt + wc * 32 + 8 * fq;
         const size_t step16 = (size_t)16 * ld;
-#pragma unroll
-        for (int ai = 0; ai < 2; ++ai) {
-#pragma unroll
-            for (int m = 0; m < 4; ++m) {
-#pragma unroll
-                for (int bj = 0; bj < 2; ++bj) { f32x4 v0 = acc[ai][bj][m][0], v1 = acc[ai][bj][m][1];
-                    if (kind == 1) {
-#pragma unroll
-                        for (int j = 0; j < 4; ++j) { v0[j] = gelu_t(v0[j]); v1[j] = gelu_t(v1[j]); } }
-                    else if (kind == 4) {
-#pragma unroll
-                        for (int j = 0; j < 4; ++j) { v0[j] = sig_(v0[j]); v1[j] = sig_(v1[j]); } }
-                    else { v0 = v0 * rst[ai][m][bj] * gv[0]; v1 = v1 * rst[ai][m][bj] * gv[1]; }
-                    *(u32x4*)(rowp + bj * HALF) = pack8(v0, v1); }
-                rowp += step16;
-                __builtin_amdgcn_sched_barrier(0); }
-            rowp += step16 * 4; }
+#define EPI1_LOOP(BODY) _Pragma("unroll") for (int ai = 0; ai < 2; ++ai) { _Pragma("unroll") for (int m = 0; m < 4; ++m) { _Pragma("unroll") for (int bj = 0; bj < 2; ++bj) { \
+            f32x4 v0 = acc[ai][bj][m][0] * kscale, v1 = acc[ai][bj][m][1] * kscale; BODY; *(u32x4*)(rowp + bj * HALF) = pack8(v0, v1); } \
+            rowp += step16; __builtin_amdgcn_sched_barrier(0); } rowp += step16 * 4; }
+        if (kind == 0) { EPI1_LOOP((void)0) }
+        else if (kind == 1) { EPI1_LOOP(_Pragma("unroll") for (int j = 0; j < 4; ++j) { v0[j] = gelu_t(v0[j]); v1[j] = gelu_t(v1[j]); }) }
+        else if (kind == 4) { EPI1_LOOP(_Pragma("unroll") for (int j = 0; j < 4; ++j) { v0[j] = sig_(v0[j]); v1[j] = sig_(v1[j]); }) }
+        else { EPI1_LOOP(v0 = v0 * rst[ai][m][bj] * gv[0]; v1 = v1 * rst[ai][m][bj] * gv[1]) }
+#undef EPI1_LOOP
     }
 };
 struct EpiMixA {
@@ -290,6 +281,18 @@
     float* F; const bf16_t* G; int ld;
     __device__ __forceinline__ void operator()(const f32x4 (&acc)[2][2][4][2], const Unit& u, int wr, int wc, int fr, int fq) const {
         const int row0 = u.pm * BM + wr * 64 + fr, col0 = u.pn * BM + wc * 32 + 4 * fq;
+        u32x2 g[2][4][2][2];
+        if (G) {
+#pragma unroll
+            for (int ai = 0; ai < 2; ++ai)
+#pragma unroll
+                for (int m = 0; m < 4; ++m)
+#pragma unroll
+                    for (int bj = 0; bj < 2; ++bj)
+#pragma unroll
+                        for (int n = 0; n < 2; ++n) g[ai][m][bj][n] = *(const u32x2*)(G + (size_t)(row0 + ai * HALF + m * 16) * ld + col0 + bj * HALF + n * 16);
+            asm volatile("" ::: "memory");
+        }
 #pragma unroll
         for (int ai = 0; ai < 2; ++ai)
 #pragma unroll
@@ -297,9 +300,9 @@
 #pragma unroll
                 for (int bj = 0; bj < 2; ++bj)
 #pragma unroll
-                    for (int n = 0; n < 2; ++n) { const size_t o = off + bj * HALF + n * 16; f32x4 v = acc[ai][bj][m][n];
-                        if (G) { const u32x2 g = *(const u32x2*)(G + o); v = v * (f32x4){bflo(g.x), bfhi(g.x), bflo(g.y), bfhi(g.y)}; }
-                        *(f32x4*)(F + o) = v; } }
+                    for (int n = 0; n < 2; ++n) { f32x4 v = acc[ai][bj][m][n];
+                        if (G) { const u32x2 gg_ = g[ai][m][bj][n]; v = v * (f32x4){bflo(gg_.x), bfhi(gg_.x), bflo(gg_.y), bfhi(gg_.y)}; }
+                        *(f32x4*)(F + off + bj * HALF + n * 16) = v; } }
     }
 };
 struct EpiMixB {
@@ -310,13 +313,22 @@
 #pragma unroll
         for (int ai = 0; ai < 2; ++ai)
 #pragma unroll
-            for (int m = 0; m < 4; ++m) { const size_t off = (size_t)(row0 + ai * HALF + m * 16) * ld + col0;
-#pragma unroll
-                for (int bj = 0; bj < 2; ++bj) { const size_t o = off + bj * HALF;
-                    const f32x4 f0 = *(const f32x4*)(F + o), f1 = *(const f32x4*)(F + o + 4); const u32x4 g = *(const u32x4*)(G + o);
-                    const f32x4 v0 = f0 + acc[ai][bj][m][0] * (f32x4){bflo(g.x), bfhi(g.x), bflo(g.y), bfhi(g.y)};
-                    const f32x4 v1 = f1 + acc[ai][bj][m][1] * (f32x4){bflo(g.z), bfhi(g.z), bflo(g.w), bfhi(g.w)};
-                    *(u32x4*)(O + o) = pack8(v0, v1); } }
+            for (int mp = 0; mp < 2; ++mp) {
+                f32x4 f[2][2][2]; u32x4 g[2][2];
+#pragma unroll
+                for (int mm = 0; mm < 2; ++mm)
+#pragma unroll
+                    for (int bj = 0; bj < 2; ++bj) { const size_t o = (size_t)(row0 + ai * HALF + (2 * mp + mm) * 16) * ld + col0 + bj * HALF;
+                        f[mm][bj][0] = *(const f32x4*)(F + o); f[mm][bj][1] = *(const f32x4*)(F + o + 4); g[mm][bj] = *(const u32x4*)(G + o); }
+                asm volatile("" ::: "memory");
+#pragma unroll
+                for (int mm = 0; mm < 2; ++mm)
+#pragma unroll
+                    for (int bj = 0; bj < 2; ++bj) { const int m = 2 * mp + mm; const size_t o = (size_t)(row0 + ai * HALF + m * 16) * ld + col0 + bj * HALF; const u32x4 gg_ = g[mm][bj];
+                        const f32x4 v0 = f[mm][bj][0] + acc[ai][bj][m][0] * (f32x4){bflo(gg_.x), bfhi(gg_.x), bflo(gg_.y), bfhi(gg_.y)};
+                        const f32x4 v1 = f[mm][bj][1] + acc[ai][bj][m][1] * (f32x4){bflo(gg_.z), bfhi(gg_.z), bflo(gg_.w), bfhi(gg_.w)};
+                        *(u32x4*)(O + o) = pack8(v0, v1); }
+                asm volatile("" ::: "memory"); }
     }
 };
 struct EpiRes {
@@ -325,28 +337,43 @@
     __device__ __forceinline__ void operator()(const f32x4 (&acc)[2][2][4][2], const Unit& u, int wr, int wc, int fr, int fq) const {
         const int row0 = u.pm * BM + wr * 64 + fr, col0 = u.pn * BM + wc * 32 + 4 * fq;
 #pragma unroll
-        for (int ai = 0; ai < 2; ++ai)
+        for (int ai = 0; ai < 2; ++ai) {
+            f32x4 xv[4][2][2];
+#pragma unroll
+            for (int m = 0; m < 4; ++m)
+#pragma unroll
+                for (int bj = 0; bj < 2; ++bj)
+#pragma unroll
+                    for (int n = 0; n < 2; ++n) xv[m][bj][n] = *(const f32x4*)(X + (size_t)(row0 + ai * HALF + m * 16) * ld + col0 + bj * HALF + n * 16);
+            asm volatile("" ::: "memory");
 #pragma unroll
             for (int m = 0; m < 4; ++m) { const int row = row0 + ai * HALF + m * 16; const size_t off = (size_t)row * ld + col0; float s = 0.f;
 #pragma unroll
                 for (int bj = 0; bj < 2; ++bj)
 #pragma unroll
-                    for (int n = 0; n < 2; ++n) { const size_t o = off + bj * HALF + n * 16; const f32x4 v = *(const f32x4*)(X + o) + acc[ai][bj][m][n];
+                    for (int n = 0; n < 2; ++n) { const size_t o = off + bj * HALF + n * 16; const f32x4 v = xv[m][bj][n] + acc[ai][bj][m][n];
                         *(f32x4*)(Fout + o) = v; u32x2 w; w.x = cvt_pk_bf16(v[0], v[1]); w.y = cvt_pk_bf16(v[2], v[3]); *(u32x2*)(O + o) = w;
                         s += (v[0] * v[0] + v[1] * v[1]) + (v[2] * v[2] + v[3] * v[3]); }
                 s += __shfl_xor(s, 16); s += __shfl_xor(s, 32);
                 if (fq == 0) unsafeAtomicAdd(ssq + row, s); }
+            asm volatile("" ::: "memory"); }
     }
 };
 struct EpiFfn {
     static constexpr bool PERM = true, AFTER_DRAIN = false;
-    bf16_t* O; const float* ssq; int ldo;
+    bf16_t* O; const float* ssq; int ldo; float kscale;
     __device__ __forceinline__ void operator()(const f32x4 (&acc)[2][2][4][2], const Unit& u, int wr, int wc, int fr, int fq) const {
         const int row0 = u.pm * BM + wr * 64 + fr, col0 = u.pn * HALF + wc * 32 + 8 * fq;
+        float sq[2][4];
 #pragma unroll
         for (int ai = 0; ai < 2; ++ai)
 #pragma unroll
-            for (int m = 0; m < 4; ++m) { const int row = row0 + ai * HALF + m * 16; const float rs = __builtin_amdgcn_rsqf(ssq[row] * (1.0f / 2048.0f) + 1e-6f);
+            for (int m = 0; m < 4; ++m) sq[ai][m] = ssq[row0 + ai * HALF + m * 16];
+        asm volatile("" ::: "memory");
+#pragma unroll
+        for (int ai = 0; ai < 2; ++ai)
+#pragma unroll
+            for (int m = 0; m < 4; ++m) { const int row = row0 + ai * HALF + m * 16; const float rs = kscale * __builtin_amdgcn_rsqf(sq[ai][m] * (1.0f / 2048.0f) + 1e-6f);
                 f32x4 v[2];
 #pragma unroll
                 for (int n = 0; n < 2; ++n)
@@ -360,20 +387,36 @@
     const float* X; const float* P; float* out; const float* ssq; int ld;
     __device__ __forceinline__ void operator()(const f32x4 (&acc)[2][2][4][2], const Unit& u, int wr, int wc, int fr, int fq) const {
         const int row0 = u.pm * BM + wr * 64 + fr, col0 = u.pn * BM + wc * 32 + 4 * fq;
+        float sq[2][4];
 #pragma unroll
         for (int ai = 0; ai < 2; ++ai)
 #pragma unroll
-            for (int m = 0; m < 4; ++m) { const int row = row0 + ai * HALF + m * 16; const size_t off = (size_t)row * ld + col0; const float rs = __builtin_amdgcn_rsqf(ssq[row] * (1.0f / 2048.0f) + 1e-6f);
-#pragma unroll
-                for (int bj = 0; bj < 2; ++bj)
-#pragma unroll
-                    for (int n = 0; n < 2; ++n) { const size_t o = off + bj * HALF + n * 16; const f32x4 xv = *(const f32x4*)(X + o), pv = *(const f32x4*)(P + o); f32x4 r;
-#pragma unroll
-                        for (int j = 0; j < 4; ++j) r[j] = xv[j] + sig_(rs * acc[ai][bj][m][n][j]) * pv[j];
-                        *(f32x4*)(out + o) = r; } }
+            for (int m = 0; m < 4; ++m) sq[ai][m] = ssq[row0 + ai * HALF + m * 16];
+#pragma unroll
+        for (int ai = 0; ai < 2; ++ai)
+#pragma unroll
+            for (int mp = 0; mp < 2; ++mp) {
+                f32x4 xv[2][2][2], pv[2][2][2];
+#pragma unroll
+                for (int mm = 0; mm < 2; ++mm)
+#pragma unroll
+                    for (int bj = 0; bj < 2; ++bj)
+#pragma unroll
+                        for (int n = 0; n < 2; ++n) { const size_t o = (size_t)(row0 + ai * HALF + (2 * mp + mm) * 16) * ld + col0 + bj * HALF + n * 16; xv[mm][bj][n] = *(const f32x4*)(X + o); pv[mm][bj][n] = *(const f32x4*)(P + o); }
+                asm volatile("" ::: "memory");
+#pragma unroll
+                for (int mm = 0; mm < 2; ++mm) { const int m = 2 * mp + mm; const float rs = __builtin_amdgcn_rsqf(sq[ai][m] * (1.0f / 2048.0f) + 1e-6f);
+#pragma unroll
+                    for (int bj = 0; bj < 2; ++bj)
+#pragma unroll
+                        for (int n = 0; n < 2; ++n) { const size_t o = (size_t)(row0 + ai * HALF + m * 16) * ld + col0 + bj * HALF + n * 16; f32x4 r;
+#pragma unroll
+                            for (int j = 0; j < 4; ++j) r[j] = xv[mm][bj][n][j] + sig_(rs * acc[ai][bj][m][n][j]) * pv[mm][bj][n][j];
+                            *(f32x4*)(out + o) = r; } }
+                asm volatile("" ::: "memory"); }
     }
 };
-template <class Epi, class Sched, bool ALIGN_EPI = false, bool SP2 = false>
+template <class Epi, class Sched, bool ALIGN_EPI = false, bool SP2 = false, int KREP = 1, int EREP = 1>
 __device__ __forceinline__ void gemm_phase(PG8_LAS unsigned char* lds, const Gemm g, const Sched& S, const Epi& E) {
     const int tid = threadIdx.x, wid = __builtin_amdgcn_readfirstlane(tid >> 6), lane = tid & 63, wr = wid >> 2, wc = wid & 3, fr = lane & 15, fq = lane >> 4;
     const int K = g.K, nt = K / BK;
@@ -428,12 +471,14 @@
     for (;;) {
         const bool has_next = S.next(ui + 1, nxt);
         const char* nA = has_next ? (const char*)g.A + (size_t)nxt.pm * tstep : cA; const char* nB = has_next ? (const char*)g.Bt + (size_t)nxt.pn * tstep : cB;
+        for (int pass = 0; pass < KREP; ++pass)
         for (int t = 0; t < nt; t += 2) {
+            const bool lastpass = (pass == KREP - 1);
             const bool last = (t == nt - 2);
             const char* a1 = cA + (size_t)(t + 1) * kstep;
-            const char* a2 = last ? nA : cA + (size_t)(t + 2) * kstep; const char* b2 = last ? nB : cB + (size_t)(t + 2) * kstep;
+            const char* a2 = last ? (lastpass ? nA : cA) : cA + (size_t)(t + 2) * kstep; const char* b2 = last ? (lastpass ? nB : cB) : cB + (size_t)(t + 2) * kstep;
             const char* a3 = a2 + kstep; const char* b3 = b2 + kstep;
-            if (last && has_next) S.a_ready(nxt);
+            if (last && has_next && lastpass) S.a_ready(nxt);
             if constexpr (SP2) {
             PG8_LDB(B0, 0, 0); PG8_LDB(B1, 0, 1); PG8_SCHED; PG8_LDA(At, 0, 0); PG8_STAGE(PG8_SA(1, 1), a1 + hstep, voffA);
             PG8_WAIT_V(8); PG8_WAIT_L(0); PG8_BAR; PG8_MMA(0, 0, At, B0); PG8_MMA(0, 1, At, B1); PG8_BAR; PG8_SCHED;
@@ -463,7 +508,7 @@
             }
         }
         if constexpr (ALIGN_EPI) { if (wr == 0) PG8_BAR; }
-        if constexpr (!Epi::AFTER_DRAIN) { E(acc, cur, wr, wc, fr, fq); S.done(cur); }
+        if constexpr (!Epi::AFTER_DRAIN) { for (int er = 0; er < EREP; ++er) E(acc, cur, wr, wc, fr, fq); S.done(cur); }
         if (!has_next) break;
 #pragma unroll
         for (int a = 0; a < 2; ++a)
@@ -493,14 +538,106 @@
 }
 }
 
+#define GAS __attribute__((address_space(1)))
+#define RLX_AGENT __ATOMIC_RELAXED, __HIP_MEMORY_SCOPE_AGENT
+#define XB_TMO      128
+#define XB_XCNT(j)  (256  + 64 * (j))
+#define XB_XSUB(j)  (1280 + 64 * (j))
+#define XB_XGEN(j)  (2304 + 64 * (j))
+#define XB_TOP      3328
+#define XB_TOPGEN   3392
+#define XCD_BAR_WORDS 3456
+#define XB_SPIN_CAP (1u << 18)
+
+__device__ __forceinline__ unsigned xb_ld(unsigned* p)              { return __hip_atomic_load(p, __ATOMIC_RELAXED, __HIP_MEMORY_SCOPE_AGENT); }
+__device__ __forceinline__ unsigned xb_add(unsigned* p, unsigned v) { return __hip_atomic_fetch_add(p, v, __ATOMIC_RELAXED, __HIP_MEMORY_SCOPE_AGENT); }
+__device__ __forceinline__ unsigned xb_xcc_id() { return (unsigned)__builtin_amdgcn_s_getreg((3 << 11) | 20) & 0xFu; }
+#define XB_SPIN(cond, bar) do { unsigned _sp = 0; while (cond) { __builtin_amdgcn_s_sleep(1); \
+    if ((++_sp & 255u) == 0u) { if (xb_ld(&(bar)[XB_TMO])) break; if (_sp > XB_SPIN_CAP) { atomicAdd(&(bar)[XB_TMO], 1u); break; } } } } while (0)
+
+struct XcdBarrier {
+    unsigned* bar; unsigned x;
+    volatile LAS unsigned* st;
+};
+
+__device__ __forceinline__ XcdBarrier xcd_barrier_post(unsigned* bar, volatile LAS unsigned* st) {
+    XcdBarrier b; b.bar = bar; b.x = xb_xcc_id(); b.st = st;
+    if (threadIdx.x == 0) (void)xb_add(&bar[XB_XCNT(b.x)], 1u);
+    return b;
+}
+__device__ __forceinline__ void xcd_barrier_complete(unsigned* bar, unsigned x, unsigned& nloc, unsigned& nx) {
+    const unsigned G = gridDim.x * gridDim.y * gridDim.z;
+    unsigned sum, cnt, mine, sp = 0u;
+    for (;;) {
+        sum = 0u; cnt = 0u; mine = 0u;
+#pragma unroll
+        for (unsigned j = 0; j < 16; ++j) { const unsigned c = xb_ld(&bar[XB_XCNT(j)]); sum += c; cnt += (c > 0u) ? 1u : 0u; mine = (j == x) ? c : mine; }
+        if (sum == G) break;
+        __builtin_amdgcn_s_sleep(1);
+        if ((++sp & 255u) == 0u) { if (xb_ld(&bar[XB_TMO])) break; if (sp > XB_SPIN_CAP) { atomicAdd(&bar[XB_TMO], 1u); break; } }
+    }
+    nloc = mine > 0u ? mine : 1u; nx = cnt > 0u ? cnt : 1u;
+}
+
+__device__ __forceinline__ void xcd_barrier(const XcdBarrier& b) {
+    asm volatile("s_waitcnt vmcnt(0)" ::: "memory");
+    __syncthreads();
+    if (threadIdx.x == 0) {
+        unsigned* bar = b.bar;
+        __builtin_amdgcn_s_waitcnt(0);
+        unsigned nloc = b.st[0], nx = b.st[1];
+        if (nloc == 0u) { xcd_barrier_complete(bar, b.x, nloc, nx); b.st[0] = nloc; b.st[1] = nx; }
+        const unsigned old = xb_add(&bar[XB_XSUB(b.x)], 1u);
+        const unsigned gen = old / nloc;
+        if (old + 1u == (gen + 1u) * nloc) {
+            __builtin_amdgcn_fence(__ATOMIC_RELEASE, "agent");
+            asm volatile("s_waitcnt vmcnt(0)" ::: "memory");
+            const unsigned og = xb_add(&bar[XB_TOP], 1u);
+            const unsigned tg = og / nx;
+            if (og + 1u == (tg + 1u) * nx) xb_add(&bar[XB_TOPGEN], 1u);
+            else XB_SPIN(xb_ld(&bar[XB_TOPGEN]) == tg, bar);
+            __builtin_amdgcn_fence(__ATOMIC_ACQUIRE, "agent");
+            xb_add(&bar[XB_XGEN(b.x)], 1u);
+            asm volatile("s_waitcnt vmcnt(0)" ::: "memory");
+        } else {
+            XB_SPIN(xb_ld(&bar[XB_XGEN(b.x)]) == gen, bar);
+            __builtin_amdgcn_fence(__ATOMIC_ACQUIRE, "agent");
+            asm volatile("s_waitcnt vmcnt(0)" ::: "memory");
+        }
+    }
+    __syncthreads();
+}
+
+
 #ifndef ONLYP
 #define ONLYP -1
 #endif
 constexpr int ONLY = ONLYP;
 #define PHON(k) (ONLY < 0 || ONLY == (k))
+#ifndef P7_KREP
+#define P7_KREP 1
+#endif
+#ifndef P7_EREP
+#define P7_EREP 1
+#endif
+#ifndef P1_KREP
+#define P1_KREP 1
+#endif
+#ifndef P1_EREP
+#define P1_EREP 1
+#endif
+#ifndef USE_CG_SYNC
+#define USE_CG_SYNC 0
+#endif
+#ifndef DUPMASK
+#define DUPMASK 0
+#endif
+#define NREP(k) (((DUPMASK >> (k)) & 1) + 1)
+constexpr size_t SM_DUMMY = 2 * MiB;
 constexpr int NWAVES = 8, NTHREADS = NWAVES * 64;
-constexpr int RING_BYTES = 131072, XCH_OFF = RING_BYTES, XCH_BYTES = 8192, LDS_BYTES = 147456;
-static_assert(XCH_OFF + XCH_BYTES <= LDS_BYTES, "LDS map");
+constexpr int RING_BYTES = 131072, XCH_OFF = RING_BYTES, XCH_BYTES = 8192, MISC_OFF = XCH_OFF + XCH_BYTES, LDS_BYTES = 147456;
+static_assert(MISC_OFF + 64 <= LDS_BYTES, "LDS map");
+constexpr size_t SM_CTL = 3 * MiB, CTL_BYTES = 65536;
 constexpr int VST_PITCH = 320, VST_BYTES = 32 * VST_PITCH;
 static_assert(NWAVES * VST_BYTES <= RING_BYTES, "attention scratch");
 
@@ -723,7 +860,14 @@
     unsigned char* ws = a.ws;
     const int lo = a.ph_lo, hi = a.ph_hi, mask = a.mask;
 #define IN(k) (lo <= (k) && (k) < hi)
+    { volatile LAS unsigned* misc = (volatile LAS unsigned*)(lds + MISC_OFF); if (tid < 16) misc[tid] = 0u; }
+    __syncthreads();
+    XcdBarrier bar = xcd_barrier_post((unsigned*)(ws + WS_SMALL + SM_CTL), (volatile LAS unsigned*)(lds + MISC_OFF));
+#if USE_CG_SYNC
 #define SEAM(k) do { if (IN(k) && IN((k) + 1)) cg::this_grid().sync(); } while (0)
+#else
+#define SEAM(k) do { if (IN(k) && IN((k) + 1)) { if ((k) == 0) cg::this_grid().sync(); else xcd_barrier(bar); } } while (0)
+#endif
     bf16_t* hb = (bf16_t*)(ws + WS_HB); bf16_t* qn = (bf16_t*)(ws + WS_QN); bf16_t* kn = (bf16_t*)(ws + WS_KN); bf16_t* vv = (bf16_t*)(ws + WS_VV); bf16_t* xr = (bf16_t*)(ws + WS_XR);
     bf16_t* gg = (bf16_t*)(ws + WS_GG); bf16_t* sgr = (bf16_t*)(ws + WS_SGR); bf16_t* sga = (bf16_t*)(ws + WS_SGA); bf16_t* pb = (bf16_t*)(ws + WS_PB);
     bf16_t* ob = (bf16_t*)(ws + WS_OB); float* mixa = (float*)(ws + WS_MIXA); float* Pp = (float*)(ws + WS_PP); bf16_t* ar = (bf16_t*)(ws + WS_AR); bf16_t* mixb = (bf16_t*)(ws + WS_MIXB);
@@ -731,16 +875,16 @@
     float* ssq1 = (float*)(ws + WS_SMALL + SM_SSQ1); float* ssq2 = (float*)(ws + WS_SMALL + SM_SSQ2);
 
 #ifndef NO_P0
-    if (IN(0)) { if (mask & F_P0) p0_prologue(a, lds, gw, ngw, lane, gtid, ngt); }
+    if (IN(0)) { for (int rep = 0; rep < NREP(0); ++rep) if (mask & F_P0) p0_prologue(a, lds, gw, ngw, lane, gtid, ngt); }
 #endif
     SEAM(0);
-    if (PHON(1) && IN(1) && (mask & F_G1)) {
+    if (PHON(1) && IN(1) && (mask & F_G1)) for (int rep = 0; rep < NREP(1); ++rep) {
         pg8::Gemm g{hb, (const bf16_t*)(ws + WS_W1), M, DIN, DM}; pg8::StaticOrder S; S.init(M, DIN, G, bx);
-        pg8::Epi1 E{xr, gg, qn, kn, vv, sgr, sga, a.q_gain, a.k_gain, (LAS float*)(lds + XCH_OFF)};
-        pg8::gemm_phase<pg8::Epi1, pg8::StaticOrder, true, true>(lds, g, S, E);
+        pg8::Epi1 E{xr, gg, qn, kn, vv, sgr, sga, a.q_gain, a.k_gain, (LAS float*)(lds + XCH_OFF), 1.0f / P1_KREP};
+        pg8::gemm_phase<pg8::Epi1, pg8::StaticOrder, true, true, P1_KREP, P1_EREP>(lds, g, S, E);
     }
     SEAM(1);
-    if (IN(2)) {
+    if (IN(2)) for (int rep = 0; rep < NREP(2); ++rep) {
 #ifndef NO_CONV
         if (mask & F_CONV) conv_phase(a, gtid, ngt);
 #endif
@@ -750,7 +894,7 @@
 #endif
     }
     SEAM(2);
-    if (IN(3)) {
+    if (IN(3)) for (int rep = 0; rep < NREP(3); ++rep) {
 #ifndef NO_RNNA
         if (mask & F_RNN) { for (int u = gw; u < NBATCH * NRB * 6 * NCHUNK; u += ngw) { const int nct = u >> 6; rnn_unit<false>((u >> 5) & 1, nct / 6, nct % 6, u & 31, a, lane); } }
 #endif
@@ -764,22 +908,22 @@
     }
     SEAM(3);
 #ifndef NO_RNNB
-    if (IN(4) && (mask & F_RNN)) { for (int u = gw; u < NBATCH * NRB * 6 * NCHUNK; u += ngw) { const int nct = u >> 6; rnn_unit<true>((u >> 5) & 1, nct / 6, nct % 6, u & 31, a, lane); } }
+    if (IN(4) && (mask & F_RNN)) for (int rep = 0; rep < NREP(4); ++rep) { for (int u = gw; u < NBATCH * NRB * 6 * NCHUNK; u += ngw) { const int nct = u >> 6; rnn_unit<true>((u >> 5) & 1, nct / 6, nct % 6, u & 31, a, lane); } }
 #endif
     SEAM(4);
-    if (PHON(5) && IN(5) && (mask & F_YR)) { pg8::Gemm g{ar, (const bf16_t*)(ws + WS_WRO), M, DM, DR}; pg8::StaticOrder S; S.init(M, DM, G, bx); pg8::EpiMixB E{mixb, mixa, sgr, DM};
+    if (PHON(5) && IN(5) && (mask & F_YR)) for (int rep = 0; rep < NREP(5); ++rep) { pg8::Gemm g{ar, (const bf16_t*)(ws + WS_WRO), M, DM, DR}; pg8::StaticOrder S; S.init(M, DM, G, bx); pg8::EpiMixB E{mixb, mixa, sgr, DM};
         pg8::gemm_phase<pg8::EpiMixB, pg8::StaticOrder, true, true>(lds, g, S, E); }
     SEAM(5);
-    if (PHON(6) && IN(6) && (mask & F_WO)) { pg8::Gemm g{mixb, (const bf16_t*)(ws + WS_WO), M, DM, DM}; pg8::StaticOrder S; S.init(M, DM, G, bx); pg8::EpiRes E{a.x, a.out, x1b, ssq1, DM};
+    if (PHON(6) && IN(6) && (mask & F_WO)) for (int rep = 0; rep < NREP(6); ++rep) { pg8::Gemm g{mixb, (const bf16_t*)(ws + WS_WO), M, DM, DM}; pg8::StaticOrder S; S.init(M, DM, G, bx); pg8::EpiRes E{a.x, a.out, x1b, (rep + 1 < NREP(6)) ? (float*)(ws + WS_SMALL + SM_DUMMY) : ssq1, DM};
         pg8::gemm_phase<pg8::EpiRes, pg8::StaticOrder, true, true>(lds, g, S, E); }
     SEAM(6);
-    if (PHON(7) && IN(7) && (mask & F_FFU)) { pg8::Gemm g{x1b, (const bf16_t*)(ws + WS_WGU), M, 2 * DFF, DM}; pg8::StaticOrder S; S.init(M, 2 * DFF, G, bx); pg8::EpiFfn E{act, ssq1, DFF};
-        pg8::gemm_phase<pg8::EpiFfn, pg8::StaticOrder, true, true>(lds, g, S, E); }
+    if (PHON(7) && IN(7) && (mask & F_FFU)) for (int rep = 0; rep < NREP(7); ++rep) { pg8::Gemm g{x1b, (const bf16_t*)(ws + WS_WGU), M, 2 * DFF, DM}; pg8::StaticOrder S; S.init(M, 2 * DFF, G, bx); pg8::EpiFfn E{act, ssq1, DFF, 1.0f / P7_KREP};
+        pg8::gemm_phase<pg8::EpiFfn, pg8::StaticOrder, true, true, P7_KREP, P7_EREP>(lds, g, S, E); }
     SEAM(7);
-    if (PHON(8) && IN(8) && (mask & F_FFD)) { pg8::Gemm g{act, (const bf16_t*)(ws + WS_WDN), M, DM, DFF}; pg8::StaticOrder S; S.init(M, DM, G, bx); pg8::EpiRes E{a.out, a.out, x2b, ssq2, DM};
+    if (PHON(8) && IN(8) && (mask & F_FFD)) for (int rep = 0; rep < NREP(8); ++rep) { pg8::Gemm g{act, (const bf16_t*)(ws + WS_WDN), M, DM, DFF}; pg8::StaticOrder S; S.init(M, DM, G, bx); const bool dmy = rep + 1 < NREP(8); pg8::EpiRes E{a.out, dmy ? mixa : a.out, x2b, dmy ? (float*)(ws + WS_SMALL + SM_DUMMY) : ssq2, DM};
         pg8::gemm_phase<pg8::EpiRes, pg8::StaticOrder, true, true>(lds, g, S, E); }
     SEAM(8);
-    if (PHON(9) && IN(9) && (mask & F_PLE)) { pg8::Gemm g{x2b, (const bf16_t*)(ws + WS_WPG), M, DM, DM}; pg8::StaticOrder S; S.init(M, DM, G, bx); pg8::EpiPle E{a.out, Pp, a.out, ssq2, DM};
+    if (PHON(9) && IN(9) && (mask & F_PLE)) for (int rep = 0; rep < NREP(9); ++rep) { pg8::Gemm g{x2b, (const bf16_t*)(ws + WS_WPG), M, DM, DM}; pg8::StaticOrder S; S.init(M, DM, G, bx); pg8::EpiPle E{a.out, Pp, (rep + 1 < NREP(9)) ? mixa : a.out, ssq2, DM};
         pg8::gemm_phase<pg8::EpiPle, pg8::StaticOrder, true, true>(lds, g, S, E); }
 #undef IN
 #undef SEAM
@@ -819,6 +963,7 @@
     a.x = x; a.p = p; a.g_mix = g_mix; a.w_in = w_in; a.conv_w = conv_w; a.conv_b = conv_b; a.w_rg_a = w_rg_a; a.b_rg_a = b_rg_a; a.w_rg_x = w_rg_x; a.b_rg_x = b_rg_x; a.lam = lam;
     a.q_gain = q_gain; a.k_gain = k_gain; a.w_rnn_out = w_rnn_out; a.w_attn_out = w_attn_out; a.w_o = w_o; a.g_ffn = g_ffn; a.w_gu = w_gu; a.w_dn = w_dn; a.g_ple = g_ple; a.w_pg = w_pg; a.w_pp = w_pp;
     a.out = out; a.ws = ws;
+    if (hipMemsetAsync(ws + WS_SMALL + SM_CTL, 0, CTL_BYTES, stream) != hipSuccess) { fprintf(stderr, "kernel_launch: memset failed\n"); return; }
 #if ONE_LAUNCH
     a.ph_lo = 0; a.ph_hi = 10; a.mask = F_ALL;
     void* kargs[] = {&a};
@@ -826,7 +971,10 @@
     if (e != hipSuccess) fprintf(stderr, "kernel_launch: cooperative launch failed: %s (grid %d)\n", hipGetErrorString(e), grid);
 #else
     constexpr int FM = FASTMASK;
-    auto fast = [&](int ph, int mask) { if (!mask) return; a.ph_lo = ph; a.ph_hi = ph + 1; a.mask = mask; hipLaunchKernelGGL(fwd, dim3(grid), dim3(NTHREADS), LDS_BYTES, stream, a); };
+#ifndef HDUP
+#define HDUP 0
+#endif
+    auto fast = [&](int ph, int mask) { if (!mask) return; a.ph_lo = ph; a.ph_hi = ph + 1; a.mask = mask; for (int rep = 0; rep < ((HDUP >> ph) & 1) + 1; ++rep) hipLaunchKernelGGL(fwd, dim3(grid), dim3(NTHREADS), LDS_BYTES, stream, a); };
     auto gemm1 = [&](const bf16_t* A, int lda, const float* W, int ldw, int wcol, const float* ks, int K, int N, NvEpi e) {
         nv_gemm<1><<<dim3(N / 64, M / 64), 256, 0, stream>>>(A, lda, W + wcol, nullptr, ldw, ks, K, e); };
     NvEpi e{};
```

Result: faster. 1.775 ms (-10.6%).
